# Kernel tuning notes

Hardware: AMD Instinct MI355X
Metric: run time of the kernel (lower is better)

The kernel has to match this reference:

```python
"""One inference step of a hybrid flow-matching backbone (2 trunk layers) serving two request groups with shared weights.

Each layer: adaLN-modulated RMSNorm -> ONE combined input projection whose columns feed three parallel mixers
(A: grouped-query attention with per-head RMS-normalised q/k and 2-D axial rotary on latent tokens, 128-query blocks;
 B: bidirectional S5 complex-diagonal state-space layer over 16-channel groups with a GLU;
 C: 2-D neighbourhood attention over the latent grid with a learned 2-D relative-position bias) plus per-branch
sigmoid gate logits; each branch is projected to D_MODEL, gated per channel, summed, then ONE output projection;
gated residual add; adaLN-modulated RMSNorm -> SwiGLU FFN -> gated residual add. Final RMSNorm.
Context tokens (modulated by c_ctx) read only context tokens; latent tokens (modulated by c) read all cached context
keys/values in the same softmax and start their scans from the cached final context scan states.

Inputs:
  x_prompt     (BATCH, SEQ, D_MODEL)             context tokens of new requests
  x_sample     (DEC_BATCH, DEC_SEQ, D_MODEL)     noisy latent tokens (grid rows = DEC_SEQ // GRID_W)
  c            (DEC_BATCH, D_MODEL)              conditioning vector of the denoising requests
  cache_ga_k   (DEC_BATCH, DEPTH, PAST_LEN, N_KV_A, HEAD_DIM)     mixer-A context keys (RMS-normed, no rotary)
  cache_ga_v   (DEC_BATCH, DEPTH, PAST_LEN, N_KV_A, HEAD_DIM)     mixer-A context values
  cache_na_k   (DEC_BATCH, DEPTH, PAST_LEN, N_HEADS_C, HEAD_DIM)  mixer-C context keys
  cache_na_v   (DEC_BATCH, DEPTH, PAST_LEN, N_HEADS_C, HEAD_DIM)  mixer-C context values
  state_ssm    (DEC_BATCH, DEPTH, 2 [fwd,bwd], 2 [re,im], SSM_GROUPS, SSM_STATE)  final context scan states
  c_ctx        (D_MODEL,)                        learned constant conditioning of context tokens
  weights stacked with a leading DEPTH axis, final_g (D_MODEL,)
Outputs (tuple):
  y_prompt   (BATCH, SEQ, D_MODEL)
  y_sample   (DEC_BATCH, DEC_SEQ, D_MODEL)
  new_ga_k   (BATCH, DEPTH, SEQ, N_KV_A, HEAD_DIM)
  new_ga_v   (BATCH, DEPTH, SEQ, N_KV_A, HEAD_DIM)
  new_na_k   (BATCH, DEPTH, SEQ, N_HEADS_C, HEAD_DIM)
  new_na_v   (BATCH, DEPTH, SEQ, N_HEADS_C, HEAD_DIM)
  new_ssm    (BATCH, DEPTH, 2, 2, SSM_GROUPS, SSM_STATE)
"""
import math
import jax, jax.numpy as jnp
from jax import lax
import numpy as np

D_MODEL = 1024
BATCH = 16
SEQ = 256
DEPTH = 2
DEC_BATCH = 4
DEC_SEQ = 2048
PAST_LEN = 256

GRID_W = 64
HEAD_DIM = 64
N_HEADS_A = 8
N_KV_A = 2
REP_A = N_HEADS_A // N_KV_A
N_HEADS_C = 4
SSM_WIDTH = 256
SSM_GROUP = 16
SSM_GROUPS = SSM_WIDTH // SSM_GROUP
SSM_STATE = 64
NA_WIN_R = 8
NA_WIN_C = 16
Q_BLOCK = 128
D_FF = -(-8 * D_MODEL // (3 * 256)) * 256
ROPE_THETA = 10000.0
ROT_HALF = HEAD_DIM // 2
ROT_FREQS = ROT_HALF // 2
WIDTH_A = N_HEADS_A * HEAD_DIM
KV_WIDTH_A = N_KV_A * HEAD_DIM
WIDTH_C = N_HEADS_C * HEAD_DIM
N_BRANCH = 3
IN_WIDTH = WIDTH_A + 2 * KV_WIDTH_A + SSM_WIDTH + 3 * WIDTH_C + N_BRANCH * D_MODEL
EPS = 1e-6


F32 = jnp.float32


def rms_norm(x, g):
    x32 = x.astype(F32)
    y = x32 * lax.rsqrt(jnp.mean(x32 * x32, axis=-1, keepdims=True) + EPS) * g.astype(F32)
    return y.astype(x.dtype)


def adaln(cvec, lp):
    m = jax.nn.silu(cvec) @ lp["w_mod"] + lp["b_mod"]
    return jnp.split(m, 6, axis=-1)


def modulate(h, shift, scale):
    return h * (1 + scale[:, None, :]) + shift[:, None, :]


def axial_rope_tables(L):
    t = jnp.arange(L)
    row = (t // GRID_W).astype(F32)
    col = (t % GRID_W).astype(F32)
    inv = 1.0 / (ROPE_THETA ** (jnp.arange(ROT_FREQS, dtype=F32) / ROT_FREQS))
    ar = row[:, None] * inv[None]
    ac = col[:, None] * inv[None]
    return jnp.cos(ar), jnp.sin(ar), jnp.cos(ac), jnp.sin(ac)


def _rot(xs, cos, sin):
    x1, x2 = xs[..., :ROT_FREQS], xs[..., ROT_FREQS:]
    return jnp.concatenate([x1 * cos - x2 * sin, x2 * cos + x1 * sin], axis=-1)


def apply_axial_rope(x, tables):
    cr, sr, cc, sc = tables
    shp = (x.shape[1],) + (1,) * (x.ndim - 3) + (ROT_FREQS,)
    cr, sr, cc, sc = (a.reshape(shp) for a in (cr, sr, cc, sc))
    x32 = x.astype(F32)
    out = jnp.concatenate([_rot(x32[..., :ROT_HALF], cr, sr), _rot(x32[..., ROT_HALF:], cc, sc)], axis=-1)
    return out.astype(x.dtype)


def blocked_attention(q, k, v):
    bsz, lq, g, r, hd = q.shape
    nb = lq // Q_BLOCK
    qb = jnp.moveaxis(q.reshape(bsz, nb, Q_BLOCK, g, r, hd), 1, 0)
    scale = HEAD_DIM ** -0.5

    def block(qi):
        s = jnp.einsum('bqgrd,bkgd->bgrqk', qi, k).astype(F32) * scale
        p = jax.nn.softmax(s, axis=-1).astype(v.dtype)
        return jnp.einsum('bgrqk,bkgd->bqgrd', p, v)

    o = lax.map(block, qb)
    return jnp.moveaxis(o, 0, 1).reshape(bsz, lq, g, r, hd)


def neighborhood_attention(q, k, v, ck, cv, bias_table):
    bsz, L, H, hd = q.shape
    rows = L // GRID_W
    wr = min(NA_WIN_R, rows)
    wc = NA_WIN_C
    nw = wr * wc
    t = jnp.arange(L)
    r = t // GRID_W
    col = t % GRID_W
    rs = jnp.clip(r - wr // 2, 0, rows - wr)
    cs = jnp.clip(col - wc // 2, 0, GRID_W - wc)
    kr = rs[:, None] + jnp.arange(wr)[None]
    kc = cs[:, None] + jnp.arange(wc)[None]
    idx = (kr[:, :, None] * GRID_W + kc[:, None, :]).reshape(L, nw)
    dr = kr - r[:, None] + (NA_WIN_R - 1)
    dc = kc - col[:, None] + (NA_WIN_C - 1)
    bias = bias_table[:, dr[:, :, None], dc[:, None, :]].reshape(H, L, nw)
    nb = L // Q_BLOCK
    qb = jnp.moveaxis(q.reshape(bsz, nb, Q_BLOCK, H, hd), 1, 0)
    ib = idx.reshape(nb, Q_BLOCK, nw)
    bb = jnp.moveaxis(bias.reshape(H, nb, Q_BLOCK, nw), 1, 0)
    scale = HEAD_DIM ** -0.5

    def block(args):
        qi, ii, bi = args
        kg = jnp.take(k, ii, axis=1)
        vg = jnp.take(v, ii, axis=1)
        s_loc = jnp.einsum('bqhd,bqwhd->bhqw', qi, kg).astype(F32) * scale + bi[None].astype(F32)
        s_ctx = jnp.einsum('bqhd,bkhd->bhqk', qi, ck).astype(F32) * scale
        p = jax.nn.softmax(jnp.concatenate([s_loc, s_ctx], axis=-1), axis=-1).astype(v.dtype)
        return (jnp.einsum('bhqw,bqwhd->bqhd', p[..., :nw], vg)
                + jnp.einsum('bhqk,bkhd->bqhd', p[..., nw:], cv))

    o = lax.map(block, (qb, ib, bb))
    return jnp.moveaxis(o, 0, 1).reshape(bsz, L, H, hd)


def _scan_combine(e1, e2):
    a1, b1 = e1
    a2, b2 = e2
    return a1 * a2, a2 * b1 + b2


def ssm_scan(u32, lam_re, lam_im, log_step, b_re, b_im, c_re, c_im, h0, reverse):
    step = jnp.exp(log_step.astype(F32))
    lam = lax.complex(lam_re.astype(F32), lam_im.astype(F32))
    lam_bar = jnp.exp(lam * step[:, None])
    b = lax.complex(b_re.astype(F32), b_im.astype(F32))
    b_bar = ((lam_bar - 1) / lam)[..., None] * b
    cmat = lax.complex(c_re.astype(F32), c_im.astype(F32))
    bu = jnp.einsum('blgc,gpc->blgp', u32.astype(jnp.complex64), b_bar)
    if reverse:
        bu = jnp.flip(bu, axis=1)
    bu = bu.at[:, 0].add(lam_bar[None] * h0)
    a = jnp.broadcast_to(lam_bar, bu.shape)
    _, h = lax.associative_scan(_scan_combine, (a, bu), axis=1)
    h_final = h[:, -1]
    if reverse:
        h = jnp.flip(h, axis=1)
    y = jnp.real(jnp.einsum('blgp,gcp->blgc', h, cmat))
    return y, h_final


def s5_mixer(u, lp, state):
    bsz, L, _ = u.shape
    u32 = u.astype(F32).reshape(bsz, L, SSM_GROUPS, SSM_GROUP)
    st = state.astype(F32)
    ys, finals = [], []
    for d in range(2):
        h0 = lax.complex(st[:, d, 0], st[:, d, 1])
        y, hf = ssm_scan(u32, lp["ssm_lam_re"][d], lp["ssm_lam_im"][d], lp["ssm_log_step"][d],
                         lp["ssm_b_re"][d], lp["ssm_b_im"][d], lp["ssm_c_re"][d], lp["ssm_c_im"][d],
                         h0, reverse=(d == 1))
        ys.append(y)
        finals.append(jnp.stack([jnp.real(hf), jnp.imag(hf)], axis=1))
    y = (ys[0] + ys[1]).reshape(bsz, L, SSM_WIDTH) + lp["ssm_d"].astype(F32) * u32.reshape(bsz, L, SSM_WIDTH)
    y = jax.nn.gelu(y)
    y = y * jax.nn.sigmoid(y @ lp["ssm_w_glu"].astype(F32))
    return y.astype(u.dtype), jnp.stack(finals, axis=1)


def project_inputs(h, lp):
    bsz, L, _ = h.shape
    p = h @ lp["w_in"]
    sizes = [WIDTH_A, KV_WIDTH_A, KV_WIDTH_A, SSM_WIDTH, WIDTH_C, WIDTH_C, WIDTH_C]
    offs = [int(o) for o in np.cumsum(sizes)]
    qa, ka, va, u, qc, kc, vc, g = jnp.split(p, offs, axis=-1)
    qa = rms_norm(qa.reshape(bsz, L, N_KV_A, REP_A, HEAD_DIM), lp["qn_g"])
    ka = rms_norm(ka.reshape(bsz, L, N_KV_A, HEAD_DIM), lp["kn_g"])
    va = va.reshape(bsz, L, N_KV_A, HEAD_DIM)
    qc = qc.reshape(bsz, L, N_HEADS_C, HEAD_DIM)
    kc = kc.reshape(bsz, L, N_HEADS_C, HEAD_DIM)
    vc = vc.reshape(bsz, L, N_HEADS_C, HEAD_DIM)
    g = g.reshape(bsz, L, N_BRANCH, D_MODEL)
    return qa, ka, va, u, qc, kc, vc, g


def merge_branches(oa, ob, oc, g, lp):
    bsz, L = oa.shape[:2]
    gs = jax.nn.sigmoid(g)
    merged = (gs[:, :, 0] * (oa.reshape(bsz, L, WIDTH_A) @ lp["w_br_a"])
              + gs[:, :, 1] * (ob @ lp["w_br_b"])
              + gs[:, :, 2] * (oc.reshape(bsz, L, WIDTH_C) @ lp["w_br_c"]))
    return merged @ lp["w_out"]


def swiglu(h, lp):
    gu = h @ lp["w_ffn_gu"]
    gt, up = jnp.split(gu, 2, axis=-1)
    return (jax.nn.silu(gt) * up) @ lp["w_ffn_d"]


def trunk_layer(x, cvec, lp, mix_fn):
    sh1, sc1, gt1, sh2, sc2, gt2 = adaln(cvec, lp)
    h = modulate(rms_norm(x, lp["norm1_g"]), sh1, sc1)
    qa, ka, va, u, qc, kc, vc, g = project_inputs(h, lp)
    oa, ob, oc, aux = mix_fn(qa, ka, va, u, qc, kc, vc)
    x = x + gt1[:, None, :] * merge_branches(oa, ob, oc, g, lp)
    h2 = modulate(rms_norm(x, lp["norm2_g"]), sh2, sc2)
    x = x + gt2[:, None, :] * swiglu(h2, lp)
    return x, aux


def setup_inputs(seed: int = 0) -> dict:
    key = jax.random.key(seed)
    ks = iter(jax.random.split(key, 48))
    nrm = lambda shape, s=1.0: jax.random.normal(next(ks), shape, F32) * s
    D = D_MODEL
    n_idx = jnp.arange(SSM_STATE, dtype=F32)
    inp = {}
    inp["x_prompt"] = nrm((BATCH, SEQ, D))
    inp["x_sample"] = nrm((DEC_BATCH, DEC_SEQ, D))
    inp["c"] = nrm((DEC_BATCH, D))
    inp["cache_ga_k"] = nrm((DEC_BATCH, DEPTH, PAST_LEN, N_KV_A, HEAD_DIM))
    inp["cache_ga_v"] = nrm((DEC_BATCH, DEPTH, PAST_LEN, N_KV_A, HEAD_DIM))
    inp["cache_na_k"] = nrm((DEC_BATCH, DEPTH, PAST_LEN, N_HEADS_C, HEAD_DIM))
    inp["cache_na_v"] = nrm((DEC_BATCH, DEPTH, PAST_LEN, N_HEADS_C, HEAD_DIM))
    inp["state_ssm"] = nrm((DEC_BATCH, DEPTH, 2, 2, SSM_GROUPS, SSM_STATE), 0.1)
    inp["c_ctx"] = nrm((D,))
    inp["w_mod"] = nrm((DEPTH, D, 6 * D), 0.5 * D ** -0.5)
    inp["b_mod"] = nrm((DEPTH, 6 * D), 0.02)
    inp["norm1_g"] = 1.0 + nrm((DEPTH, D), 0.01)
    inp["w_in"] = nrm((DEPTH, D, IN_WIDTH), D ** -0.5)
    inp["qn_g"] = 1.0 + nrm((DEPTH, HEAD_DIM), 0.01)
    inp["kn_g"] = 1.0 + nrm((DEPTH, HEAD_DIM), 0.01)
    inp["ssm_lam_re"] = -0.5 + nrm((DEPTH, 2, SSM_GROUPS, SSM_STATE), 0.01)
    inp["ssm_lam_im"] = math.pi * n_idx + nrm((DEPTH, 2, SSM_GROUPS, SSM_STATE), 0.01)
    inp["ssm_log_step"] = jax.random.uniform(next(ks), (DEPTH, 2, SSM_GROUPS), F32,
                                             minval=math.log(1e-3), maxval=math.log(1e-1))
    inp["ssm_b_re"] = nrm((DEPTH, 2, SSM_GROUPS, SSM_STATE, SSM_GROUP), (2 * SSM_GROUP) ** -0.5)
    inp["ssm_b_im"] = nrm((DEPTH, 2, SSM_GROUPS, SSM_STATE, SSM_GROUP), (2 * SSM_GROUP) ** -0.5)
    inp["ssm_c_re"] = nrm((DEPTH, 2, SSM_GROUPS, SSM_GROUP, SSM_STATE), SSM_STATE ** -0.5)
    inp["ssm_c_im"] = nrm((DEPTH, 2, SSM_GROUPS, SSM_GROUP, SSM_STATE), SSM_STATE ** -0.5)
    inp["ssm_d"] = nrm((DEPTH, SSM_WIDTH))
    inp["ssm_w_glu"] = nrm((DEPTH, SSM_WIDTH, SSM_WIDTH), SSM_WIDTH ** -0.5)
    inp["na_bias"] = nrm((DEPTH, N_HEADS_C, 2 * NA_WIN_R - 1, 2 * NA_WIN_C - 1), 0.02)
    inp["w_br_a"] = nrm((DEPTH, WIDTH_A, D), WIDTH_A ** -0.5)
    inp["w_br_b"] = nrm((DEPTH, SSM_WIDTH, D), SSM_WIDTH ** -0.5)
    inp["w_br_c"] = nrm((DEPTH, WIDTH_C, D), WIDTH_C ** -0.5)
    inp["w_out"] = nrm((DEPTH, D, D), D ** -0.5)
    inp["norm2_g"] = 1.0 + nrm((DEPTH, D), 0.01)
    inp["w_ffn_gu"] = nrm((DEPTH, D, 2 * D_FF), D ** -0.5)
    inp["w_ffn_d"] = nrm((DEPTH, D_FF, D), D_FF ** -0.5)
    inp["final_g"] = 1.0 + nrm((D,), 0.01)
    return inp


def reference(x_prompt, x_sample, c, cache_ga_k, cache_ga_v, cache_na_k, cache_na_v, state_ssm, c_ctx,
              w_mod, b_mod, norm1_g, w_in, qn_g, kn_g, ssm_lam_re, ssm_lam_im, ssm_log_step,
              ssm_b_re, ssm_b_im, ssm_c_re, ssm_c_im, ssm_d, ssm_w_glu, na_bias,
              w_br_a, w_br_b, w_br_c, w_out, norm2_g, w_ffn_gu, w_ffn_d, final_g):
    def layer_params(i):
        return dict(w_mod=w_mod[i], b_mod=b_mod[i], norm1_g=norm1_g[i], w_in=w_in[i], qn_g=qn_g[i],
                    kn_g=kn_g[i], ssm_lam_re=ssm_lam_re[i], ssm_lam_im=ssm_lam_im[i],
                    ssm_log_step=ssm_log_step[i], ssm_b_re=ssm_b_re[i], ssm_b_im=ssm_b_im[i],
                    ssm_c_re=ssm_c_re[i], ssm_c_im=ssm_c_im[i], ssm_d=ssm_d[i], ssm_w_glu=ssm_w_glu[i],
                    na_bias=na_bias[i], w_br_a=w_br_a[i], w_br_b=w_br_b[i], w_br_c=w_br_c[i],
                    w_out=w_out[i], norm2_g=norm2_g[i], w_ffn_gu=w_ffn_gu[i], w_ffn_d=w_ffn_d[i])

    xp = x_prompt
    bp = xp.shape[0]
    cvec_ctx = c_ctx[None, :]
    zero_state = jnp.zeros((bp, 2, 2, SSM_GROUPS, SSM_STATE), F32)
    ga_k, ga_v, na_k, na_v, ssm_st = [], [], [], [], []
    for i in range(DEPTH):
        lp = layer_params(i)

        def ctx_mix(qa, ka, va, u, qc, kc, vc, lp=lp):
            oa = blocked_attention(qa, ka, va)
            ob, st = s5_mixer(u, lp, zero_state)
            oc = blocked_attention(qc[:, :, :, None, :], kc, vc)[:, :, :, 0, :]
            return oa, ob, oc, (ka, va, kc, vc, st)

        xp, (ka_i, va_i, kc_i, vc_i, st_i) = trunk_layer(xp, cvec_ctx, lp, ctx_mix)
        ga_k.append(ka_i)
        ga_v.append(va_i)
        na_k.append(kc_i)
        na_v.append(vc_i)
        ssm_st.append(st_i)
    y_prompt = rms_norm(xp, final_g)
    new_ga_k = jnp.stack(ga_k, axis=1)
    new_ga_v = jnp.stack(ga_v, axis=1)
    new_na_k = jnp.stack(na_k, axis=1)
    new_na_v = jnp.stack(na_v, axis=1)
    new_ssm = jnp.stack(ssm_st, axis=1)

    xs = x_sample
    rope = axial_rope_tables(xs.shape[1])
    for i in range(DEPTH):
        lp = layer_params(i)
        cka, cva = cache_ga_k[:, i], cache_ga_v[:, i]
        ckc, cvc = cache_na_k[:, i], cache_na_v[:, i]
        st0 = state_ssm[:, i]

        def lat_mix(qa, ka, va, u, qc, kc, vc, lp=lp, cka=cka, cva=cva, ckc=ckc, cvc=cvc, st0=st0):
            qr = apply_axial_rope(qa, rope)
            kr = apply_axial_rope(ka, rope)
            oa = blocked_attention(qr, jnp.concatenate([cka.astype(kr.dtype), kr], axis=1),
                                   jnp.concatenate([cva.astype(va.dtype), va], axis=1))
            ob, _ = s5_mixer(u, lp, st0)
            oc = neighborhood_attention(qc, kc, vc, ckc.astype(kc.dtype), cvc.astype(vc.dtype), lp["na_bias"])
            return oa, ob, oc, None

        xs, _ = trunk_layer(xs, c, lp, lat_mix)
    y_sample = rms_norm(xs, final_g)

    return (y_prompt, y_sample, new_ga_k, new_ga_v, new_na_k, new_na_v, new_ssm)
```

## Files before the change

### kernel.hip

```cpp
#include <hip/hip_runtime.h>
#include <hip/hip_cooperative_groups.h>
#include <hip/hip_bf16.h>
#include <cstdio>
#include <cstdint>
namespace cg = cooperative_groups;

#ifndef MK_MULTI
#define MK_MULTI 0
#endif

namespace pg8 {
#define PG8_LAS __attribute__((address_space(3)))
typedef unsigned short bf16_t;
typedef short bf16x8 __attribute__((ext_vector_type(8)));
typedef float f32x4 __attribute__((ext_vector_type(4)));
typedef unsigned u32x4 __attribute__((ext_vector_type(4)));
constexpr int BM = 256, BK = 64, HALF = 128, HTB = HALF * BK * 2  , STAGE_BYTES = 8 * HTB, NXCD = 8, WGM = 8;

__host__ __device__ __forceinline__ int lds_byte(int r, int c) { const int st = (r >> 4) * 2 + (c >> 5), rr = r & 15, cc = c & 31, ob = rr * 64 + cc * 2; return st * 1024 + (ob ^ (((ob >> 9) & 1) << 5)); }
__host__ __device__ __forceinline__ void stage_rc(int b, int& R, int& C) { const int st = b / 1024, sb = b % 1024, swz = sb ^ (((sb >> 9) & 1) << 5); R = (st >> 1) * 16 + swz / 64; C = (st & 1) * 32 + (swz % 64) / 2; }
__host__ __device__ __forceinline__ int perm32(int rho) { const int n = rho >> 4, i = rho & 15; return 8 * (i >> 2) + 4 * n + (i & 3); }

struct Unit { int pm, pn; };
struct Gemm { const bf16_t* A; const bf16_t* Bt; int M, N, K; };

struct StaticOrder {
    int nM, nN, nwg, G, c;
    __host__ __device__ void init(int M, int N, int G_, int c_) { nM = M / BM; nN = N / BM; nwg = nM * nN; G = G_; c = c_; }
    __host__ __device__ bool next(int i, Unit& u) const {
        const long L = (long)i * G + c; if (L >= nwg) return false;
        int wgid = (int)L; { const int q = nwg / NXCD, r = nwg % NXCD, xcd = wgid % NXCD, off = wgid / NXCD; wgid = (xcd < r ? xcd * (q + 1) : r * (q + 1) + (xcd - r) * q) + off; }
        const int nig = WGM * nN, gid = wgid / nig, fm = gid * WGM, gsz = (nM - fm) < WGM ? (nM - fm) : WGM;
        u.pm = fm + ((wgid % nig) % gsz); u.pn = (wgid % nig) / gsz; return true;
    }
    __device__ __forceinline__ void a_ready(const Unit&) const {}
    __device__ __forceinline__ void done(const Unit&) const {}
};

__device__ __forceinline__ unsigned cvt_pk_bf16(float lo, float hi) { unsigned r; asm volatile("v_cvt_pk_bf16_f32 %0, %1, %2" : "=v"(r) : "v"(lo), "v"(hi)); return r; }
typedef float f32x2 __attribute__((ext_vector_type(2)));
template <class Epi, class Sched, bool ALIGN_EPI = false, bool SP2 = false>
__device__ __forceinline__ void gemm_phase(PG8_LAS unsigned char* lds, const Gemm g, const Sched& S, const Epi& E, const int wid) {
    int lane; asm volatile("v_mbcnt_lo_u32_b32 %0, -1, 0\n\tv_mbcnt_hi_u32_b32 %0, -1, %0" : "=v"(lane)); const int tid = wid * 64 + lane, wr = wid >> 2, wc = wid & 3, fr = lane & 15, fq = lane >> 4;
    const int K = g.K, nt = K / BK;
    unsigned voffA[2], voffB[2];
#pragma unroll
    for (int i = 0; i < 2; ++i) { int R, C; stage_rc(tid * 16 + i * 8192, R, C); const int Rb = Epi::PERM ? ((R & ~31) + perm32(R & 31)) : R;
        voffA[i] = (unsigned)(R * K + C) * 2u; voffB[i] = (unsigned)(Rb * K + C) * 2u; }
    const size_t kstep = (size_t)(BK * 2);
    const size_t hstep = (size_t)HALF * K * 2;
    const size_t tstep = 2 * hstep;
    const unsigned ldsw = (unsigned)wid * 1024u;
    const int aoff = lds_byte(wr * 64 + fr, fq * 8), boff = lds_byte(wc * 32 + fr, fq * 8);
#define PG8_SA(b, h) (((b) * 2 + (h)) * HTB)
#define PG8_SB(b, h) ((4 + (b) * 2 + (h)) * HTB)
#define PG8_STAGE(bufoff, gbase, voff) do { _Pragma("unroll") for (int _i = 0; _i < 2; ++_i) \
        __builtin_amdgcn_global_load_lds((const unsigned*)((const char*)(gbase) + (voff)[_i]), (PG8_LAS unsigned*)(lds + (bufoff) + ldsw + _i * 8192), 16, 0, 0); } while (0)
#define PG8_LDA(dst, b, h) do { _Pragma("unroll") for (int m = 0; m < 4; ++m) _Pragma("unroll") for (int k = 0; k < 2; ++k) dst[m][k] = *(const PG8_LAS bf16x8*)(lds + PG8_SA(b, h) + aoff + m * 2048 + k * 1024); } while (0)
#define PG8_LDB(dst, b, h) do { _Pragma("unroll") for (int n = 0; n < 2; ++n) _Pragma("unroll") for (int k = 0; k < 2; ++k) dst[n][k] = *(const PG8_LAS bf16x8*)(lds + PG8_SB(b, h) + boff + n * 2048 + k * 1024); } while (0)
#define PG8_MMA(ai, bj, At, Bt) do { __builtin_amdgcn_s_setprio(1); _Pragma("unroll") for (int m = 0; m < 4; ++m) _Pragma("unroll") for (int n = 0; n < 2; ++n) _Pragma("unroll") for (int k = 0; k < 2; ++k) \
        acc[ai][bj][m][n] = __builtin_amdgcn_mfma_f32_16x16x32_bf16(Bt[n][k], At[m][k], acc[ai][bj][m][n], 0, 0, 0); __builtin_amdgcn_s_setprio(0); } while (0)
#define PG8_WAIT_V(n) asm volatile("s_waitcnt vmcnt(" #n ")" ::: "memory")
#define PG8_WAIT_L(n) asm volatile("s_waitcnt lgkmcnt(" #n ")" ::: "memory")
#define PG8_BAR __builtin_amdgcn_s_barrier()
#define PG8_SCHED __builtin_amdgcn_sched_barrier(0)
    Unit cur, nxt; int ui = 0;
    if (!S.next(0, cur)) return;
    f32x4 acc[2][2][4][2];
#pragma unroll
    for (int a = 0; a < 2; ++a)
#pragma unroll
        for (int b = 0; b < 2; ++b)
#pragma unroll
            for (int m = 0; m < 4; ++m)
#pragma unroll
                for (int n = 0; n < 2; ++n) acc[a][b][m][n] = (f32x4){0.f, 0.f, 0.f, 0.f};
    bf16x8 At[4][2], B0[2][2], B1[2][2];
    const char* cA = (const char*)g.A + (size_t)cur.pm * tstep; const char* cB = (const char*)g.Bt + (size_t)cur.pn * tstep;
    S.a_ready(cur);
    if constexpr (SP2) {
        PG8_STAGE(PG8_SB(0, 0), cB, voffB); PG8_STAGE(PG8_SB(0, 1), cB + hstep, voffB); PG8_STAGE(PG8_SA(0, 0), cA, voffA); PG8_STAGE(PG8_SA(0, 1), cA + hstep, voffA);
        if (wr == 1) PG8_BAR;
        PG8_WAIT_V(2); PG8_BAR;
        PG8_STAGE(PG8_SB(1, 0), cB + kstep, voffB); PG8_STAGE(PG8_SA(1, 0), cA + kstep, voffA); PG8_STAGE(PG8_SB(1, 1), cB + hstep + kstep, voffB);
        PG8_WAIT_V(6); PG8_BAR;
    } else {
        PG8_STAGE(PG8_SB(0, 0), cB, voffB); PG8_STAGE(PG8_SA(0, 0), cA, voffA); PG8_STAGE(PG8_SB(0, 1), cB + hstep, voffB); PG8_STAGE(PG8_SA(0, 1), cA + hstep, voffA);
        if (wr == 1) PG8_BAR;
        PG8_WAIT_V(4); PG8_BAR;
        PG8_STAGE(PG8_SB(1, 0), cB + kstep, voffB); PG8_STAGE(PG8_SA(1, 0), cA + kstep, voffA); PG8_STAGE(PG8_SB(1, 1), cB + hstep + kstep, voffB);
        PG8_WAIT_V(6); PG8_BAR;
    }
    for (;;) {
        const bool has_next = S.next(ui + 1, nxt);
        const char* nA = has_next ? (const char*)g.A + (size_t)nxt.pm * tstep : cA; const char* nB = has_next ? (const char*)g.Bt + (size_t)nxt.pn * tstep : cB;
        for (int t = 0; t < nt; t += 2) {
            const bool last = (t == nt - 2);
            const char* a1 = cA + (size_t)(t + 1) * kstep;
            const char* a2 = last ? nA : cA + (size_t)(t + 2) * kstep; const char* b2 = last ? nB : cB + (size_t)(t + 2) * kstep;
            const char* a3 = a2 + kstep; const char* b3 = b2 + kstep;
            if (last && has_next) S.a_ready(nxt);
            if constexpr (SP2) {
            PG8_LDB(B0, 0, 0); PG8_LDB(B1, 0, 1); PG8_SCHED; PG8_LDA(At, 0, 0); PG8_STAGE(PG8_SA(1, 1), a1 + hstep, voffA);
            PG8_WAIT_V(8); PG8_WAIT_L(0); PG8_BAR; PG8_MMA(0, 0, At, B0); PG8_MMA(0, 1, At, B1); PG8_BAR; PG8_SCHED;
            PG8_LDA(At, 0, 1); PG8_STAGE(PG8_SB(0, 0), b2, voffB); PG8_STAGE(PG8_SB(0, 1), b2 + hstep, voffB); PG8_STAGE(PG8_SA(0, 0), a2, voffA);
            PG8_WAIT_V(8); PG8_WAIT_L(0); PG8_BAR; PG8_MMA(1, 0, At, B0); PG8_MMA(1, 1, At, B1); PG8_BAR; PG8_SCHED;
            PG8_LDB(B0, 1, 0); PG8_LDB(B1, 1, 1); PG8_SCHED; PG8_LDA(At, 1, 0); PG8_STAGE(PG8_SA(0, 1), a2 + hstep, voffA);
            PG8_WAIT_V(8); PG8_WAIT_L(0); PG8_BAR; PG8_MMA(0, 0, At, B0); PG8_MMA(0, 1, At, B1); PG8_BAR; PG8_SCHED;
            PG8_LDA(At, 1, 1); PG8_STAGE(PG8_SB(1, 0), b3, voffB); PG8_STAGE(PG8_SB(1, 1), b3 + hstep, voffB); PG8_STAGE(PG8_SA(1, 0), a3, voffA);
            PG8_WAIT_V(8); PG8_WAIT_L(0); PG8_BAR; PG8_MMA(1, 0, At, B0); PG8_MMA(1, 1, At, B1); PG8_BAR; PG8_SCHED;
            } else {
            PG8_LDB(B0, 0, 0); PG8_SCHED; PG8_LDA(At, 0, 0); PG8_STAGE(PG8_SA(1, 1), a1 + hstep, voffA);
            PG8_WAIT_L(8); PG8_BAR; PG8_WAIT_L(0); PG8_MMA(0, 0, At, B0); PG8_BAR; PG8_SCHED;
            PG8_LDB(B1, 0, 1); PG8_STAGE(PG8_SB(0, 0), b2, voffB);
            PG8_BAR; PG8_WAIT_L(0); PG8_MMA(0, 1, At, B1); PG8_BAR;
            PG8_LDA(At, 0, 1); PG8_STAGE(PG8_SA(0, 0), a2, voffA);
            PG8_BAR; PG8_WAIT_L(0); PG8_MMA(1, 0, At, B0); PG8_BAR; PG8_SCHED;
            PG8_STAGE(PG8_SB(0, 1), b2 + hstep, voffB);
            PG8_WAIT_V(6); PG8_BAR; PG8_MMA(1, 1, At, B1); PG8_BAR;
            PG8_LDB(B0, 1, 0); PG8_SCHED; PG8_LDA(At, 1, 0); PG8_STAGE(PG8_SA(0, 1), a2 + hstep, voffA);
            PG8_WAIT_L(8); PG8_BAR; PG8_WAIT_L(0); PG8_MMA(0, 0, At, B0); PG8_BAR; PG8_SCHED;
            PG8_LDB(B1, 1, 1); PG8_STAGE(PG8_SB(1, 0), b3, voffB);
            PG8_BAR; PG8_WAIT_L(0); PG8_MMA(0, 1, At, B1); PG8_BAR;
            PG8_LDA(At, 1, 1); PG8_STAGE(PG8_SA(1, 0), a3, voffA);
            PG8_BAR; PG8_WAIT_L(0); PG8_MMA(1, 0, At, B0); PG8_BAR; PG8_SCHED;
            PG8_STAGE(PG8_SB(1, 1), b3 + hstep, voffB);
            PG8_WAIT_V(6); PG8_BAR; PG8_MMA(1, 1, At, B1); PG8_BAR;
            }
        }
        if constexpr (ALIGN_EPI) { if (wr == 0) PG8_BAR; }
        if constexpr (!Epi::AFTER_DRAIN) { E(acc, cur, wr, wc, fr, fq); S.done(cur); }
        if (!has_next) break;
#pragma unroll
        for (int a = 0; a < 2; ++a)
#pragma unroll
            for (int b = 0; b < 2; ++b)
#pragma unroll
                for (int m = 0; m < 4; ++m)
#pragma unroll
                    for (int n = 0; n < 2; ++n) acc[a][b][m][n] = (f32x4){0.f, 0.f, 0.f, 0.f};
        cur = nxt; cA = nA; cB = nB; ++ui;
        if constexpr (ALIGN_EPI) { if (wr == 1) PG8_BAR; }
    }
    PG8_WAIT_V(0);
    if constexpr (!ALIGN_EPI) { if (wr == 0) PG8_BAR; }
    PG8_BAR;
    if constexpr (Epi::AFTER_DRAIN) { E.fused(acc, cur, wr, wc, fr, fq, lds, wid, lane); S.done(cur); }
#undef PG8_SA
#undef PG8_SB
#undef PG8_STAGE
#undef PG8_LDA
#undef PG8_LDB
#undef PG8_MMA
#undef PG8_WAIT_V
#undef PG8_WAIT_L
#undef PG8_BAR
#undef PG8_SCHED
}
}

#define LAS __attribute__((address_space(3)))
typedef unsigned short bf16;
typedef short bf16x8 __attribute__((ext_vector_type(8)));
typedef short s16x4 __attribute__((ext_vector_type(4)));
typedef float f32x4 __attribute__((ext_vector_type(4)));
typedef float f32x16 __attribute__((ext_vector_type(16)));
typedef unsigned u32x4 __attribute__((ext_vector_type(4)));
typedef unsigned u32x2 __attribute__((ext_vector_type(2)));
typedef float f32x2_t __attribute__((ext_vector_type(2)));
typedef __bf16 bf16x2_t __attribute__((ext_vector_type(2)));

constexpr int M_TOK = 12288, M_CTX = 4096, DM = 1024, NIN = 4864, DFF = 2816, NGU = 5632;
constexpr float EPS = 1e-6f, LOG2E = 1.4426950408889634f, C2 = 0.125f * 1.4426950408889634f;
constexpr size_t MiB = 1u << 20;
constexpr size_t WS_ROPE = 0, WS_QKG = 16384, WS_BAR = 32768, WS_MOD = 65536, WS_SSMF = 512 * 1024, WS_CKAK = 1 * MiB, WS_CKAV = 1 * MiB + 512 * 1024, WS_CKCK = 2 * MiB, WS_CKCV = 3 * MiB;
constexpr size_t WS_W = 4 * MiB;
constexpr size_t W_IN = WS_W, W_BRA = W_IN + 2ull * NIN * DM * 2, W_BRB = W_BRA + 2ull * DM * 512 * 2, W_BRC = W_BRB + 2ull * DM * 256 * 2, W_OUT = W_BRC + 2ull * DM * 256 * 2,
                 W_GU = W_OUT + 2ull * DM * DM * 2, W_FD = W_GU + 2ull * NGU * DM * 2, W_GLU = W_FD + 2ull * DM * DFF * 2, W_END = W_GLU + 2ull * 256 * 256 * 2;
constexpr size_t WS_H = 65 * MiB;
constexpr size_t WS_QKVU = 89 * MiB;
constexpr size_t WS_QA = WS_QKVU, WS_KA = WS_QA + 12 * MiB, WS_VA = WS_KA + 3 * MiB, WS_U = WS_VA + 3 * MiB, WS_QC = WS_U + 12 * MiB, WS_KC = WS_QC + 6 * MiB, WS_VC = WS_KC + 6 * MiB;
constexpr size_t WS_GATES = 137 * MiB;
constexpr size_t WS_OA = 209 * MiB, WS_OB = 221 * MiB, WS_OC = 227 * MiB, WS_PAR = 233 * MiB, WS_END = 235 * MiB;
constexpr int P_N1G = 0, P_N2G = 2048, P_FING = 4096, P_SSM0 = 5120, P_LAMR = 37888, P_LAMI = 41984, P_LSTEP = 46080, P_BRE = 46144, P_BIM = 111680, P_CRE = 177216, P_CIM = 242752, P_SSMD = 308288, P_NAB = 308800;
static_assert(W_END <= WS_H, "weights fit");
constexpr size_t O_YP = 0, O_YS = 4194304, O_GAK = 12582912, O_GAV = 13631488, O_NAK = 14680064, O_NAV = 16777216, O_SSM = 18874368;
constexpr int LDS_BYTES = 147456;

__device__ __forceinline__ unsigned cvtpk(float lo, float hi) { f32x2_t v = {lo, hi}; bf16x2_t b = __builtin_convertvector(v, bf16x2_t); return __builtin_bit_cast(unsigned, b); }
__device__ __forceinline__ float bf2f(unsigned b) { return __uint_as_float(b << 16); }
__device__ __forceinline__ float sigmoidf_(float v) { return 1.0f / (1.0f + __expf(-v)); }
template <int K> __device__ __forceinline__ float xor_shfl(float v) {
    return __uint_as_float((unsigned)__builtin_amdgcn_ds_swizzle((int)__float_as_uint(v), (K << 10) | 0x1F));
}
__device__ __forceinline__ float sum_xor32(float v) { auto rr = __builtin_amdgcn_permlane32_swap(__float_as_uint(v), __float_as_uint(v), false, false); return __uint_as_float(rr[0]) + __uint_as_float(rr[1]); }
__device__ __forceinline__ float wave_sum(float v) {
    v += xor_shfl<1>(v); v += xor_shfl<2>(v); v += xor_shfl<4>(v); v += xor_shfl<8>(v); v += xor_shfl<16>(v);
    return sum_xor32(v);
}
__device__ __forceinline__ int crow(int r, int hi) { return (r & 3) + 8 * (r >> 2) + 4 * hi; }
__device__ __forceinline__ int clampi(int v, int lo, int hi) { return v < lo ? lo : (v > hi ? hi : v); }
#define FRESH_LANE() ({ int l__; asm volatile("v_mbcnt_lo_u32_b32 %0, -1, 0\n\tv_mbcnt_hi_u32_b32 %0, -1, %0" : "=v"(l__)); l__; })
#ifndef DBG_SSM
#define DBG_SSM 1.0f
#endif
#ifndef DBG_GAK
#define DBG_GAK 1.0f
#endif
#ifndef DBG_GAV
#define DBG_GAV 1.0f
#endif
#define VM_WAIT0() asm volatile("s_waitcnt vmcnt(0)" ::: "memory")

#define XB_TMO      128
#define XB_XCNT(j)  (256  + 64 * (j))
#define XB_XSUB(j)  (1280 + 64 * (j))
#define XB_XGEN(j)  (2304 + 64 * (j))
#define XB_TOP      3328
#define XB_TOPGEN   3392
#define XCD_BAR_WORDS 3456
#define XB_SPIN_CAP (1u << 18)

__device__ __forceinline__ unsigned xb_ld(unsigned* p)              { return __hip_atomic_load(p, __ATOMIC_RELAXED, __HIP_MEMORY_SCOPE_AGENT); }
__device__ __forceinline__ unsigned xb_add(unsigned* p, unsigned v) { return __hip_atomic_fetch_add(p, v, __ATOMIC_RELAXED, __HIP_MEMORY_SCOPE_AGENT); }
__device__ __forceinline__ unsigned xb_xcc_id() { return (unsigned)__builtin_amdgcn_s_getreg((3 << 11) | 20) & 0xFu; }
#define XB_SPIN(cond, bar) do { unsigned _sp = 0; while (cond) { __builtin_amdgcn_s_sleep(1); \
    if ((++_sp & 255u) == 0u) { if (xb_ld(&(bar)[XB_TMO])) break; if (_sp > XB_SPIN_CAP) { atomicAdd(&(bar)[XB_TMO], 1u); break; } } } } while (0)

struct XcdBarrier {
    unsigned* bar; unsigned x;
    volatile LAS unsigned* st;
};

__device__ __forceinline__ XcdBarrier xcd_barrier_post(unsigned* bar, volatile LAS unsigned* st) {
    XcdBarrier b; b.bar = bar; b.x = xb_xcc_id(); b.st = st;
    if (threadIdx.x == 0) (void)xb_add(&bar[XB_XCNT(b.x)], 1u);
    return b;
}
__device__ __forceinline__ void xcd_barrier_complete(unsigned* bar, unsigned x, unsigned& nloc, unsigned& nx) {
    const unsigned G = gridDim.x * gridDim.y * gridDim.z;
    unsigned sum, cnt, mine, sp = 0u;
    for (;;) {
        sum = 0u; cnt = 0u; mine = 0u;
#pragma unroll
        for (unsigned j = 0; j < 16; ++j) { const unsigned c = xb_ld(&bar[XB_XCNT(j)]); sum += c; cnt += (c > 0u) ? 1u : 0u; mine = (j == x) ? c : mine; }
        if (sum == G) break;
        __builtin_amdgcn_s_sleep(1);
        if ((++sp & 255u) == 0u) { if (xb_ld(&bar[XB_TMO])) break; if (sp > XB_SPIN_CAP) { atomicAdd(&bar[XB_TMO], 1u); break; } }
    }
    nloc = mine > 0u ? mine : 1u; nx = cnt > 0u ? cnt : 1u;
}

__device__ __forceinline__ void xcd_barrier(const XcdBarrier& b) {
    asm volatile("s_waitcnt vmcnt(0)" ::: "memory");
    __syncthreads();
    if (threadIdx.x == 0) {
        unsigned* bar = b.bar;
        __builtin_amdgcn_s_waitcnt(0);
        unsigned nloc = b.st[0], nx = b.st[1];
        if (nloc == 0u) { xcd_barrier_complete(bar, b.x, nloc, nx); b.st[0] = nloc; b.st[1] = nx; }
        const unsigned old = xb_add(&bar[XB_XSUB(b.x)], 1u);
        const unsigned gen = old / nloc;
        if (old + 1u == (gen + 1u) * nloc) {
            __builtin_amdgcn_fence(__ATOMIC_RELEASE, "agent");
            asm volatile("s_waitcnt vmcnt(0)" ::: "memory");
            const unsigned og = xb_add(&bar[XB_TOP], 1u);
            const unsigned tg = og / nx;
            if (og + 1u == (tg + 1u) * nx) xb_add(&bar[XB_TOPGEN], 1u);
            else XB_SPIN(xb_ld(&bar[XB_TOPGEN]) == tg, bar);
            __builtin_amdgcn_fence(__ATOMIC_ACQUIRE, "agent");
            xb_add(&bar[XB_XGEN(b.x)], 1u);
            asm volatile("s_waitcnt vmcnt(0)" ::: "memory");
        } else {
            XB_SPIN(xb_ld(&bar[XB_XGEN(b.x)]) == gen, bar);
            __builtin_amdgcn_fence(__ATOMIC_ACQUIRE, "agent");
            asm volatile("s_waitcnt vmcnt(0)" ::: "memory");
        }
    }
    __syncthreads();
}
using pg8::Unit;
struct EpiIn {
    static constexpr bool PERM = false, AFTER_DRAIN = false;
    unsigned char* ws; float* out; int layer;
    __device__ __forceinline__ void operator()(const f32x4 (&acc)[2][2][4][2], const Unit& u, int wr, int wc, int fr_, int fq_) const {
        const int ln_ = FRESH_LANE(), fr = ln_ & 15, fq = ln_ >> 4;
        const int pn = u.pn; const bool ctx = u.pm < 16;
        const int rb = u.pm * 256 + wr * 64 + fr;
        if (pn >= 7) {
#pragma unroll
            for (int ai = 0; ai < 2; ++ai)
#pragma unroll
                for (int m = 0; m < 4; ++m) {
                    const int row = rb + ai * 128 + m * 16;
                    bf16* gp = (bf16*)(ws + WS_GATES) + (size_t)row * 3072 + (pn - 7) * 256 + 64 * wc + 4 * fq;
#pragma unroll
                    for (int bj = 0; bj < 2; ++bj)
#pragma unroll
                        for (int n = 0; n < 2; ++n) { const f32x4 v = acc[ai][bj][m][n]; u32x2 w; w.x = cvtpk(sigmoidf_(v[0]), sigmoidf_(v[1])); w.y = cvtpk(sigmoidf_(v[2]), sigmoidf_(v[3])); *(u32x2*)(gp + 32 * bj + 16 * n) = w; }
                }
        } else if (pn == 3) {
#pragma unroll
            for (int ai = 0; ai < 2; ++ai)
#pragma unroll
                for (int m = 0; m < 4; ++m) {
                    const int row = rb + ai * 128 + m * 16;
                    float* up = (float*)(ws + WS_U) + (size_t)row * 256 + 64 * wc + 4 * fq;
#pragma unroll
                    for (int bj = 0; bj < 2; ++bj)
#pragma unroll
                        for (int n = 0; n < 2; ++n) *(f32x4*)(up + 32 * bj + 16 * n) = acc[ai][bj][m][n];
                }
        } else if (pn >= 4) {
            bf16* base = (bf16*)(ws + (pn == 4 ? WS_QC : (pn == 5 ? WS_KC : WS_VC)));
            const float sc = pn == 4 ? C2 : 1.0f;
            float* ob = out + (pn == 5 ? O_NAK : O_NAV);
#pragma unroll
            for (int ai = 0; ai < 2; ++ai)
#pragma unroll
                for (int m = 0; m < 4; ++m) {
                    const int row = rb + ai * 128 + m * 16;
                    int b, t; size_t hrow;
                    if (ctx) { b = row >> 8; t = row & 255; hrow = (size_t)(b * 4 + wc) * 256 + t; } else { const int r2 = row - 4096; b = r2 >> 11; t = r2 & 2047; hrow = (size_t)4096 * 4 + (size_t)(b * 4 + wc) * 2048 + t; }
                    bf16* dp = base + hrow * 64 + 4 * fq;
#pragma unroll
                    for (int bj = 0; bj < 2; ++bj)
#pragma unroll
                        for (int n = 0; n < 2; ++n) { const f32x4 v = acc[ai][bj][m][n] * sc; u32x2 w; w.x = cvtpk(v[0], v[1]); w.y = cvtpk(v[2], v[3]); *(u32x2*)(dp + 32 * bj + 16 * n) = w; }
                    if (ctx && pn >= 5) { float* op = ob + ((size_t)(b * 2 + layer) * 256 + t) * 256 + wc * 64 + 4 * fq;
#pragma unroll
                        for (int bj = 0; bj < 2; ++bj)
#pragma unroll
                            for (int n = 0; n < 2; ++n) *(f32x4*)(op + 32 * bj + 16 * n) = acc[ai][bj][m][n]; }
                }
        } else {
            const bool isQ = pn < 2, isV = (pn == 2 && wc >= 2);
            const int h = isQ ? 4 * pn + wc : (wc & 1);
            const float* gsrc = (const float*)(ws + WS_QKG) + (layer * 2 + (isQ ? 0 : 1)) * 64 + 4 * fq;
            f32x4 gg[2][2];
#pragma unroll
            for (int bj = 0; bj < 2; ++bj)
#pragma unroll
                for (int n = 0; n < 2; ++n) gg[bj][n] = *(const f32x4*)(gsrc + 32 * bj + 16 * n);
            bf16* base = (bf16*)(ws + (isQ ? WS_QA : (isV ? WS_VA : WS_KA)));
            const int nh = isQ ? 8 : 2;
            float* ob = out + (isV ? O_GAV : O_GAK);
#pragma unroll
            for (int ai = 0; ai < 2; ++ai)
#pragma unroll
                for (int m = 0; m < 4; ++m) {
                    const int row = rb + ai * 128 + m * 16;
                    f32x4 v[2][2];
#pragma unroll
                    for (int bj = 0; bj < 2; ++bj)
#pragma unroll
                        for (int n = 0; n < 2; ++n) v[bj][n] = acc[ai][bj][m][n];
                    if (!isV) {
                        float ss = 0.f;
#pragma unroll
                        for (int bj = 0; bj < 2; ++bj)
#pragma unroll
                            for (int n = 0; n < 2; ++n) ss += (v[bj][n][0] * v[bj][n][0] + v[bj][n][1] * v[bj][n][1]) + (v[bj][n][2] * v[bj][n][2] + v[bj][n][3] * v[bj][n][3]);
                        ss += xor_shfl<16>(ss); ss = sum_xor32(ss);
                        const float rstd = rsqrtf(ss * (1.0f / 64.0f) + EPS);
#pragma unroll
                        for (int bj = 0; bj < 2; ++bj)
#pragma unroll
                            for (int n = 0; n < 2; ++n) v[bj][n] = v[bj][n] * rstd * gg[bj][n];
                    }
                    int b, t; size_t hrow;
                    if (ctx) { b = row >> 8; t = row & 255; hrow = (size_t)(b * nh + h) * 256 + t; }
                    else {
                        const int r2 = row - 4096; b = r2 >> 11; t = r2 & 2047; hrow = (size_t)4096 * nh + (size_t)(b * nh + h) * 2048 + t;
                        if (!isV) {
#pragma unroll
                            for (int bj = 0; bj < 2; ++bj) {
                                const int pos = bj ? (t & 63) : (t >> 6);
                                const float* tp = (const float*)(ws + WS_ROPE) + (pos * 16 + 4 * fq) * 2;
                                const f32x4 c01 = *(const f32x4*)tp, c23 = *(const f32x4*)(tp + 4);
                                const f32x4 cs = {c01[0], c01[2], c23[0], c23[2]}, sn = {c01[1], c01[3], c23[1], c23[3]};
                                const f32x4 x1 = v[bj][0], x2 = v[bj][1];
                                v[bj][0] = x1 * cs - x2 * sn; v[bj][1] = x2 * cs + x1 * sn;
                            }
                        }
                    }
                    if (ctx && !isQ) { float* op = ob + ((size_t)(b * 2 + layer) * 256 + t) * 128 + h * 64 + 4 * fq;
#pragma unroll
                        for (int bj = 0; bj < 2; ++bj)
#pragma unroll
                            for (int n = 0; n < 2; ++n) *(f32x4*)(op + 32 * bj + 16 * n) = v[bj][n] * (isV ? DBG_GAV : DBG_GAK); }
                    const float sc = isQ ? C2 : 1.0f;
                    bf16* dp = base + hrow * 64 + 4 * fq;
#pragma unroll
                    for (int bj = 0; bj < 2; ++bj)
#pragma unroll
                        for (int n = 0; n < 2; ++n) { const f32x4 x = v[bj][n] * sc; u32x2 w; w.x = cvtpk(x[0], x[1]); w.y = cvtpk(x[2], x[3]); *(u32x2*)(dp + 32 * bj + 16 * n) = w; }
                }
        }
        VM_WAIT0();
    }
};

struct EpiRes {
    static constexpr bool PERM = false, AFTER_DRAIN = false;
    const float* xc; const float* xl; float* xo; const float* mod;
    __device__ __forceinline__ void operator()(const f32x4 (&acc)[2][2][4][2], const Unit& u, int wr, int wc, int fr_, int fq_) const {
        const int ln_ = FRESH_LANE(), fr = ln_ & 15, fq = ln_ >> 4;
        const int cv = u.pm < 16 ? 0 : 1 + ((u.pm - 16) >> 3);
        const int col0 = u.pn * 256 + wc * 32 + 4 * fq;
        f32x4 gv[2][2];
#pragma unroll
        for (int bj = 0; bj < 2; ++bj)
#pragma unroll
            for (int n = 0; n < 2; ++n) gv[bj][n] = *(const f32x4*)(mod + cv * 6144 + col0 + bj * 128 + n * 16);
#pragma unroll
        for (int ai = 0; ai < 2; ++ai)
#pragma unroll
            for (int m = 0; m < 4; ++m) {
                const int row = u.pm * 256 + ai * 128 + wr * 64 + m * 16 + fr;
                const float* xs = row < 4096 ? xc + (size_t)row * 1024 : xl + (size_t)(row - 4096) * 1024;
                float* xd = xo + (size_t)row * 1024;
#pragma unroll
                for (int bj = 0; bj < 2; ++bj)
#pragma unroll
                    for (int n = 0; n < 2; ++n) { const int c = col0 + bj * 128 + n * 16; const f32x4 xv = *(const f32x4*)(xs + c); *(f32x4*)(xd + c) = xv + gv[bj][n] * acc[ai][bj][m][n]; }
                asm volatile("" ::: "memory");
            }
        VM_WAIT0();
    }
};

struct EpiSwiglu {
    static constexpr bool PERM = false, AFTER_DRAIN = false;
    bf16* ACT;
    __device__ __forceinline__ void operator()(const f32x4 (&acc)[2][2][4][2], const Unit& u, int wr, int wc, int fr_, int fq_) const {
        const int ln_ = FRESH_LANE(), fr = ln_ & 15, fq = ln_ >> 4;
#pragma unroll
        for (int ai = 0; ai < 2; ++ai)
#pragma unroll
            for (int m = 0; m < 4; ++m) {
                const int row = u.pm * 256 + ai * 128 + wr * 64 + m * 16 + fr;
                bf16* ap = ACT + (size_t)row * DFF + u.pn * 128 + wc * 32 + 4 * fq;
#pragma unroll
                for (int n = 0; n < 2; ++n) { const f32x4 g = acc[ai][0][m][n], up = acc[ai][1][m][n]; f32x4 r;
#pragma unroll
                    for (int i = 0; i < 4; ++i) r[i] = g[i] * sigmoidf_(g[i]) * up[i];
                    u32x2 w; w.x = cvtpk(r[0], r[1]); w.y = cvtpk(r[2], r[3]); *(u32x2*)(ap + 16 * n) = w; }
                asm volatile("" ::: "memory");
            }
        VM_WAIT0();
    }
};

struct EpiGlu {
    static constexpr bool PERM = false, AFTER_DRAIN = false;
    bf16* OB;
    __device__ __forceinline__ void operator()(const f32x4 (&acc)[2][2][4][2], const Unit& u, int wr, int wc, int fr_, int fq_) const {
        const int ln_ = FRESH_LANE(), fr = ln_ & 15, fq = ln_ >> 4;
#pragma unroll
        for (int ai = 0; ai < 2; ++ai)
#pragma unroll
            for (int m = 0; m < 4; ++m) {
                const int row = u.pm * 256 + ai * 128 + wr * 64 + m * 16 + fr;
                bf16* p = OB + (size_t)row * 256 + wc * 32 + 4 * fq;
#pragma unroll
                for (int bj = 0; bj < 2; ++bj)
#pragma unroll
                    for (int n = 0; n < 2; ++n) { bf16* q = p + bj * 128 + n * 16; const u32x2 yv = *(const u32x2*)q; const f32x4 a = acc[ai][bj][m][n];
                        const float y0 = bf2f(yv.x & 0xffffu), y1 = bf2f(yv.x >> 16), y2 = bf2f(yv.y & 0xffffu), y3 = bf2f(yv.y >> 16);
                        u32x2 w; w.x = cvtpk(y0 * sigmoidf_(a[0]), y1 * sigmoidf_(a[1])); w.y = cvtpk(y2 * sigmoidf_(a[2]), y3 * sigmoidf_(a[3])); *(u32x2*)q = w; }
                asm volatile("" ::: "memory");
            }
        VM_WAIT0();
    }
};

template <int MODE> struct EpiBr {
    static constexpr bool PERM = false, AFTER_DRAIN = false;
    const bf16* G; float* MF; bf16* MG;
    __device__ __forceinline__ void operator()(const f32x4 (&acc)[2][2][4][2], const Unit& u, int wr, int wc, int fr_, int fq_) const {
        const int ln_ = FRESH_LANE(), fr = ln_ & 15, fq = ln_ >> 4;
        const int col0 = u.pn * 256 + wc * 32 + 4 * fq;
#pragma unroll
        for (int ai = 0; ai < 2; ++ai)
#pragma unroll
            for (int m = 0; m < 4; ++m) {
                const int row = u.pm * 256 + ai * 128 + wr * 64 + m * 16 + fr;
#pragma unroll
                for (int bj = 0; bj < 2; ++bj)
#pragma unroll
                    for (int n = 0; n < 2; ++n) { const int c = col0 + bj * 128 + n * 16; const u32x2 gv = *(const u32x2*)(G + (size_t)row * 3072 + c); const f32x4 a = acc[ai][bj][m][n];
                        f32x4 r = {bf2f(gv.x & 0xffffu) * a[0], bf2f(gv.x >> 16) * a[1], bf2f(gv.y & 0xffffu) * a[2], bf2f(gv.y >> 16) * a[3]};
#ifdef DBG_ZERO_BR
                        if (MODE == DBG_ZERO_BR) r = r * 0.0f;
#endif
                        float* mp = MF + (size_t)row * 1024 + c;
                        if (MODE >= 1) r = r + *(const f32x4*)mp;
                        if (MODE <= 1) *(f32x4*)mp = r;
                        else { u32x2 w; w.x = cvtpk(r[0], r[1]); w.y = cvtpk(r[2], r[3]); *(u32x2*)(MG + (size_t)row * 1024 + c) = w; } }
                asm volatile("" ::: "memory");
            }
        VM_WAIT0();
    }
};

namespace att {
constexpr int SLOTB = 8192, LDS_K = 0, LDS_V = 16384, LDS_WS = 32768, LDS_OST = 34816, LDS_BIAS = 67584;
constexpr float THR = 8.0f;
#define SBAR() __builtin_amdgcn_sched_barrier(0)
__device__ __forceinline__ void glds16(const void* gsrc, unsigned lds_dst) { unsigned keep;
    asm volatile("s_mov_b32 %0, m0\n\ts_mov_b32 m0, %2\n\ts_nop 0\n\tglobal_load_lds_dwordx4 %1, off\n\ts_mov_b32 m0, %0" : "=&s"(keep) : "v"(gsrc), "s"(lds_dst) : "memory"); }
#define WAIT_BAR0() asm volatile("s_waitcnt vmcnt(0) lgkmcnt(0)\n\ts_barrier" ::: "memory")
typedef LAS const char* lds_cptr;
__device__ __forceinline__ void qkt(f32x16& p0, f32x16& p1, lds_cptr kb, const bf16x8* qr, const f32x16& negm) {
#pragma unroll
    for (int d0 = 0; d0 < 4; ++d0) {
        const bf16x8 b0 = *(const LAS bf16x8*)(kb + d0 * 2048);
        const bf16x8 b1 = *(const LAS bf16x8*)(kb + d0 * 2048 + 512);
        if (d0 == 0) { p0 = __builtin_amdgcn_mfma_f32_32x32x16_bf16(b0, qr[0], negm, 0, 0, 0); p1 = __builtin_amdgcn_mfma_f32_32x32x16_bf16(b1, qr[0], negm, 0, 0, 0); }
        else { p0 = __builtin_amdgcn_mfma_f32_32x32x16_bf16(b0, qr[d0], p0, 0, 0, 0); p1 = __builtin_amdgcn_mfma_f32_32x32x16_bf16(b1, qr[d0], p1, 0, 0, 0); }
    }
}
__device__ __forceinline__ float rowmax(const f32x16& p0, const f32x16& p1) {
    float a = fmaxf(fmaxf(p0[0], p0[1]), p1[0]), b = fmaxf(fmaxf(p0[2], p0[3]), p1[1]); a = fmaxf(fmaxf(a, p1[2]), p1[3]);
#pragma unroll
    for (int r = 4; r < 16; r += 4) { a = fmaxf(fmaxf(a, p0[r]), p0[r + 1]); b = fmaxf(fmaxf(b, p0[r + 2]), p0[r + 3]); a = fmaxf(fmaxf(a, p1[r]), p1[r + 1]); b = fmaxf(fmaxf(b, p1[r + 2]), p1[r + 3]); }
    const float m = fmaxf(a, b);
    auto rr = __builtin_amdgcn_permlane32_swap(__float_as_uint(m), __float_as_uint(m), false, false);
    return fmaxf(__uint_as_float(rr[0]), __uint_as_float(rr[1]));
}
__device__ __forceinline__ void pv(f32x16* o, int vb, bf16x8 pa0, bf16x8 pa1, bf16x8 pa2, bf16x8 pa3) {
#pragma unroll
    for (int d0 = 0; d0 < 2; ++d0) { s16x4 lo[4], hi[4];
#pragma unroll
        for (int ks = 0; ks < 4; ++ks) {
            asm volatile("ds_read_b64_tr_b16 %0,%1 offset:%c2" : "=&v"(lo[ks]) : "v"(vb), "i"(d0 * 4096 + ks * 1024) : "memory");
            asm volatile("ds_read_b64_tr_b16 %0,%1 offset:%c2" : "=&v"(hi[ks]) : "v"(vb), "i"(d0 * 4096 + ks * 1024 + 512) : "memory"); }
        asm volatile("s_waitcnt lgkmcnt(0)" ::: "memory"); SBAR();
#define PK(k) (bf16x8){lo[k][0], lo[k][1], lo[k][2], lo[k][3], hi[k][0], hi[k][1], hi[k][2], hi[k][3]}
        o[d0] = __builtin_amdgcn_mfma_f32_32x32x16_bf16(pa0, PK(0), o[d0], 0, 0, 0);
        o[d0] = __builtin_amdgcn_mfma_f32_32x32x16_bf16(pa1, PK(1), o[d0], 0, 0, 0);
        o[d0] = __builtin_amdgcn_mfma_f32_32x32x16_bf16(pa2, PK(2), o[d0], 0, 0, 0);
        o[d0] = __builtin_amdgcn_mfma_f32_32x32x16_bf16(pa3, PK(3), o[d0], 0, 0, 0);
#undef PK
    }
}
template <bool NA>
__device__ __forceinline__ void attn_unit(const bf16* Qw, const bf16* Kc, const bf16* Vc, const bf16* Kl, const bf16* Vl, int NT,
                                          bf16* Ow, int opitch, char* shm, int qrow, int rlo, const float* biasg, const int wid) {
    const int lane = FRESH_LANE(), tid = wid * 64 + lane, r32 = lane & 31, hi = lane >> 5;
    const unsigned lds0 = (unsigned)(uintptr_t)shm;
    const lds_cptr shm3 = (lds_cptr)shm;
    LAS float* wsf = (LAS float*)(shm3 + LDS_WS) + wid * 64;
    LAS float* bias_s = (LAS float*)(shm3 + LDS_BIAS);
    if (NA) { if (tid < 465) bias_s[tid] = biasg[tid] * LOG2E; }
    const int koff = lane * 64 + wid * 8;
    const int voff = (16 * (wid & 3) + (lane >> 2)) * 64 + (wid >> 2) * 32 + (lane & 3) * 8;
    const unsigned kdst = lds0 + LDS_K + wid * 1024, vdst = lds0 + LDS_V + wid * 1024;
#define ATT_DMA(t, slot) do { const bf16* kt_ = (t) < 4 ? Kc + (t) * 4096 : Kl + ((t) - 4) * 4096; const bf16* vt_ = (t) < 4 ? Vc + (t) * 4096 : Vl + ((t) - 4) * 4096; \
        glds16(kt_ + koff, (unsigned)__builtin_amdgcn_readfirstlane(kdst + (slot))); glds16(vt_ + voff, (unsigned)__builtin_amdgcn_readfirstlane(vdst + (slot))); } while (0)
    ATT_DMA(0, 0);
    bf16x8 qr[4];
#pragma unroll
    for (int d0 = 0; d0 < 4; ++d0) qr[d0] = *(const bf16x8*)(Qw + (size_t)r32 * 64 + d0 * 16 + hi * 8);
    float mhat = 0.f, l_reg = 0.f; f32x16 o[2]; o[0] = f32x16{}; o[1] = f32x16{}; f32x16 negm = f32x16{};
    const lds_cptr kp0 = shm3 + LDS_K + hi * 1024 + r32 * 16;
    const int vb0 = (int)(lds0 + LDS_V) + ((lane >> 4) & 1) * 32 + (lane & 3) * 8 + (4 * hi + ((lane & 15) >> 2)) * 64;
    const int qc = (wid & 1) * 32 + r32, cs = clampi(qc - 8, 0, 48), rs = clampi(qrow - 4, 0, 24);
    for (int t = 0; t < NT; ++t) {
        WAIT_BAR0();
        const int slot = (t & 1) * SLOTB;
        if (t + 1 < NT) ATT_DMA(t + 1, SLOTB - slot);
        f32x16 p0, p1;
        qkt(p0, p1, kp0 + slot, qr, negm);
        if (NA && t >= 4) {
            const int kr = rlo + t - 4;
            if (kr < rs || kr >= rs + 8) {
#pragma unroll
                for (int r = 0; r < 16; ++r) { p0[r] = -INFINITY; p1[r] = -INFINITY; }
            } else {
                const LAS float* brow = bias_s + (kr - qrow + 7) * 31;
#pragma unroll
                for (int r = 0; r < 16; ++r) {
                    const int kc = crow(r, hi);
                    const int i0 = clampi(kc - qc + 15, 0, 30), i1 = clampi(kc + 32 - qc + 15, 0, 30);
                    const float b0 = brow[i0], b1 = brow[i1];
                    p0[r] = ((unsigned)(kc - cs) < 16u) ? p0[r] + b0 : -INFINITY;
                    p1[r] = ((unsigned)(kc + 32 - cs) < 16u) ? p1[r] + b1 : -INFINITY;
                }
            }
        }
        const float rm = rowmax(p0, p1);
        if (t == 0 || __any(rm > THR)) {
            const float dl = (t == 0) ? rm : fmaxf(rm, 0.f);
            mhat += dl;
#pragma unroll
            for (int r = 0; r < 16; ++r) { p0[r] -= dl; p1[r] -= dl; negm[r] = -mhat; }
            if (t > 0) {
                const float f = __builtin_amdgcn_exp2f(-dl); l_reg *= f;
                if (hi == 0) wsf[r32] = f;
                asm volatile("s_waitcnt lgkmcnt(0)" ::: "memory");
#pragma unroll
                for (int r = 0; r < 16; ++r) { const float fr_ = wsf[crow(r, hi)]; o[0][r] *= fr_; o[1][r] *= fr_; }
                asm volatile("s_waitcnt lgkmcnt(0)" ::: "memory");
            }
        }
        float sacc = 0.f;
#pragma unroll
        for (int r = 0; r < 16; ++r) { p0[r] = __builtin_amdgcn_exp2f(p0[r]); p1[r] = __builtin_amdgcn_exp2f(p1[r]); sacc += p0[r] + p1[r]; }
        l_reg += sacc;
        u32x4 pw0, pw1, pw2, pw3;
        pw0 = (u32x4){cvtpk(p0[0], p0[1]), cvtpk(p0[2], p0[3]), cvtpk(p0[4], p0[5]), cvtpk(p0[6], p0[7])};
        pw1 = (u32x4){cvtpk(p0[8], p0[9]), cvtpk(p0[10], p0[11]), cvtpk(p0[12], p0[13]), cvtpk(p0[14], p0[15])};
        pw2 = (u32x4){cvtpk(p1[0], p1[1]), cvtpk(p1[2], p1[3]), cvtpk(p1[4], p1[5]), cvtpk(p1[6], p1[7])};
        pw3 = (u32x4){cvtpk(p1[8], p1[9]), cvtpk(p1[10], p1[11]), cvtpk(p1[12], p1[13]), cvtpk(p1[14], p1[15])};
        SBAR();
        pv(o, vb0 + slot, __builtin_bit_cast(bf16x8, pw0), __builtin_bit_cast(bf16x8, pw1), __builtin_bit_cast(bf16x8, pw2), __builtin_bit_cast(bf16x8, pw3));
    }
    { auto rr = __builtin_amdgcn_permlane32_swap(__float_as_uint(l_reg), __float_as_uint(l_reg), false, false); l_reg = __uint_as_float(rr[0]) + __uint_as_float(rr[1]); }
    if (hi == 0) wsf[32 + r32] = l_reg; asm volatile("s_waitcnt lgkmcnt(0)" ::: "memory");
    float rli[16];
#pragma unroll
    for (int r = 0; r < 16; ++r) rli[r] = __builtin_amdgcn_rcpf(wsf[32 + crow(r, hi)]);
    { LAS bf16* stg = (LAS bf16*)(shm3 + LDS_OST) + wid * 2048;
#pragma unroll
      for (int r = 0; r < 16; ++r) { const int orow = crow(r, hi);
#pragma unroll
          for (int d0 = 0; d0 < 2; ++d0) stg[orow * 64 + d0 * 32 + r32] = (bf16)(cvtpk(o[d0][r] * rli[r], 0.f) & 0xffffu); }
      asm volatile("s_waitcnt lgkmcnt(0)" ::: "memory");
#pragma unroll
      for (int i = 0; i < 4; ++i) { const int row = i * 8 + (lane >> 3), ch = lane & 7; const u32x4 v = *(const LAS u32x4*)(stg + row * 64 + ch * 8); *(u32x4*)(Ow + (size_t)row * opitch + ch * 8) = v; } }
    asm volatile("s_waitcnt vmcnt(0) lgkmcnt(0)\n\ts_barrier" ::: "memory");
#undef ATT_DMA
}
#undef SBAR
#undef WAIT_BAR0
}

struct SsmArgs { const float *lam_re, *lam_im, *log_step, *b_re, *b_im, *c_re, *c_im;
                 const float* U; float* YF; float* YB; float* F; const float* h0; float* out_ssm; int layer; };
constexpr int SSM_PITCH = 132, SSM_WAVE_BYTES = 32 * SSM_PITCH * 4;
__device__ __forceinline__ void split8(const float* v, bf16x8& h, bf16x8& l) {
    unsigned hw[4], lw[4];
#pragma unroll
    for (int i = 0; i < 4; ++i) { const unsigned w = cvtpk(v[2 * i], v[2 * i + 1]); hw[i] = w; const float r0 = v[2 * i] - bf2f(w & 0xffffu), r1 = v[2 * i + 1] - bf2f(w >> 16); lw[i] = cvtpk(r0, r1); }
    h = __builtin_bit_cast(bf16x8, (u32x4){hw[0], hw[1], hw[2], hw[3]}); l = __builtin_bit_cast(bf16x8, (u32x4){lw[0], lw[1], lw[2], lw[3]});
}
__device__ __forceinline__ void ssm_unit(const SsmArgs& A, int mode, int b, int g, int d, int k, LAS float* buf) {
    const int lane = FRESH_LANE();
    const int hi = lane >> 5, l31 = lane & 31, fr = lane & 15, fq = lane >> 4;
    const int gd = d * 16 + g;
    const float step = expf(A.log_step[gd]);
    float ar[2], ai[2], cr[2], ci[2];
#pragma unroll
    for (int q = 0; q < 2; ++q) { const int p = l31 + 32 * q; const float lr = A.lam_re[gd * 64 + p], li = A.lam_im[gd * 64 + p];
        const float e = expf(lr * step); float s, c; sincosf(li * step, &s, &c); ar[q] = e * c; ai[q] = e * s;
        const float den = 1.0f / (lr * lr + li * li), xr = ar[q] - 1.0f; cr[q] = (xr * lr + ai[q] * li) * den; ci[q] = (ai[q] * lr - xr * li) * den; }
    float Bf[4][8];
#pragma unroll
    for (int q = 0; q < 2; ++q) { const int p = l31 + 32 * q; const float* br = A.b_re + ((size_t)gd * 64 + p) * 16; const float* bi = A.b_im + ((size_t)gd * 64 + p) * 16;
#pragma unroll
        for (int c4 = 0; c4 < 4; ++c4) { const f32x4 r = *(const f32x4*)(br + 4 * c4), im = *(const f32x4*)(bi + 4 * c4);
#pragma unroll
            for (int h2 = 0; h2 < 2; ++h2) { const float re_ = hi ? r[2 * h2 + 1] : r[2 * h2], im_ = hi ? im[2 * h2 + 1] : im[2 * h2];
                Bf[q][2 * c4 + h2] = cr[q] * re_ - ci[q] * im_; Bf[2 + q][2 * c4 + h2] = cr[q] * im_ + ci[q] * re_; } } }
    bf16x8 Cf[4];
#pragma unroll
    for (int ks = 0; ks < 4; ++ks) { const float* cp = (ks < 2 ? A.c_re : A.c_im) + ((size_t)gd * 16 + fr) * 64 + 32 * (ks & 1) + 8 * fq; const float sg = ks < 2 ? 1.0f : -1.0f;
        const f32x4 c0 = *(const f32x4*)cp * sg, c1 = *(const f32x4*)(cp + 4) * sg;
        Cf[ks] = __builtin_bit_cast(bf16x8, (u32x4){cvtpk(c0[0], c0[1]), cvtpk(c0[2], c0[3]), cvtpk(c1[0], c1[1]), cvtpk(c1[2], c1[3])}); }
    const float sar = hi ? ar[1] : ar[0], sai = hi ? ai[1] : ai[0];
    const int L = mode == 0 ? 256 : 2048; const int seqrow0 = mode == 0 ? b * 256 : 4096 + b * 2048;
    float hr = 0.f, hm = 0.f;
    if (mode == 2) {
        const size_t so = ((((size_t)(b * 2 + A.layer) * 2 + d) * 2) * 16 + g) * 64 + lane;
        hr = A.h0[so]; hm = A.h0[so + 16 * 64];
        float pr = sar, pi = sai;
#pragma unroll
        for (int i = 0; i < 8; ++i) { const float nr = pr * pr - pi * pi, ni = 2.0f * pr * pi; pr = nr; pi = ni; }
        for (int kk = 0; kk < k; ++kk) { const size_t fo = ((((size_t)(b * 16 + g) * 2 + d) * 8 + kk) * 2) * 64 + lane; const float fr_ = A.F[fo], fi_ = A.F[fo + 64];
            const float nr = pr * hr - pi * hm + fr_, ni = pr * hm + pi * hr + fi_; hr = nr; hm = ni; }
    }
    float* Y = A.YF + (size_t)d * ((size_t)M_TOK * 256);
#ifdef DBG_SSM_F32
    float dbre[16], dbim[16];
    { const float ccr = hi ? cr[1] : cr[0], cci = hi ? ci[1] : ci[0]; const float* br = A.b_re + ((size_t)gd * 64 + lane) * 16; const float* bi = A.b_im + ((size_t)gd * 64 + lane) * 16;
#pragma unroll
      for (int c = 0; c < 16; ++c) { dbre[c] = ccr * br[c] - cci * bi[c]; dbim[c] = ccr * bi[c] + cci * br[c]; } }
#endif
    for (int sc = 0; sc < 8; ++sc) {
        const int s0 = 256 * k + 32 * sc;
#ifdef DBG_SSM_F32
        for (int j = 0; j < 32; ++j) { const int s = s0 + j; const int t = d ? L - 1 - s : s; const float* up = A.U + (size_t)(seqrow0 + t) * 256 + g * 16; float a_r = 0.f, a_i = 0.f;
#pragma unroll
            for (int c = 0; c < 16; ++c) { const float uv = up[c]; a_r = fmaf(dbre[c], uv, a_r); a_i = fmaf(dbim[c], uv, a_i); }
            buf[j * SSM_PITCH + lane] = a_r; buf[j * SSM_PITCH + 64 + lane] = a_i; }
#else
        { const int s = s0 + l31; const int t = d ? L - 1 - s : s;
          const float* up = A.U + (size_t)(seqrow0 + t) * 256 + g * 16;
          float ua[8];
#pragma unroll
          for (int c4 = 0; c4 < 4; ++c4) { const f32x4 x = *(const f32x4*)(up + 4 * c4); ua[2 * c4] = hi ? x[1] : x[0]; ua[2 * c4 + 1] = hi ? x[3] : x[2]; }
#pragma unroll
          for (int n = 0; n < 4; ++n) { f32x16 D = f32x16{};
#pragma unroll
              for (int kk = 0; kk < 8; ++kk) D = __builtin_amdgcn_mfma_f32_32x32x2f32(ua[kk], Bf[n][kk], D, 0, 0, 0);
#pragma unroll
              for (int r = 0; r < 16; ++r) buf[crow(r, hi) * SSM_PITCH + 32 * n + l31] = D[r]; } }
#endif
#pragma unroll
        for (int j = 0; j < 32; ++j) { const float re = buf[j * SSM_PITCH + lane], im = buf[j * SSM_PITCH + 64 + lane];
            const float nr = fmaf(sar, hr, fmaf(-sai, hm, re)), ni = fmaf(sar, hm, fmaf(sai, hr, im)); hr = nr; hm = ni;
            if (mode != 1) { buf[j * SSM_PITCH + lane] = hr; buf[j * SSM_PITCH + 64 + lane] = hm; } }
        if (mode != 1) {
#pragma unroll
            for (int rt = 0; rt < 2; ++rt) { f32x4 acc = {0.f, 0.f, 0.f, 0.f};
#pragma unroll
                for (int ks = 0; ks < 4; ++ks) { const LAS float* hp = buf + (16 * rt + fr) * SSM_PITCH + 32 * ks + 8 * fq; const f32x4 h0 = *(const LAS f32x4*)hp, h1 = *(const LAS f32x4*)(hp + 4);
                    const bf16x8 ahh = __builtin_bit_cast(bf16x8, (u32x4){cvtpk(h0[0], h0[1]), cvtpk(h0[2], h0[3]), cvtpk(h1[0], h1[1]), cvtpk(h1[2], h1[3])});
                    acc = __builtin_amdgcn_mfma_f32_16x16x32_bf16(ahh, Cf[ks], acc, 0, 0, 0); }
#pragma unroll
                for (int r = 0; r < 4; ++r) { const int s = s0 + 16 * rt + 4 * fq + r; const int t = d ? L - 1 - s : s; Y[(size_t)(seqrow0 + t) * 256 + g * 16 + fr] = acc[r]; } }
        }
    }
    if (mode == 0) { const size_t so = ((((size_t)(b * 2 + A.layer) * 2 + d) * 2) * 16 + g) * 64 + lane; A.out_ssm[so] = hr * DBG_SSM; A.out_ssm[so + 16 * 64] = hm * DBG_SSM; }
    if (mode == 1) { const size_t fo = ((((size_t)(b * 16 + g) * 2 + d) * 8 + k) * 2) * 64 + lane; A.F[fo] = hr; A.F[fo + 64] = hm; }
}

__device__ __forceinline__ void norm_mod_rows(const float* xc, const float* xl, const float* g, const float* mod, int sh_off, int sc_off, bf16* H, int gw, int NGW, int lane) {
    for (int row = gw; row < M_TOK; row += NGW) {
        const float* xr = row < 4096 ? xc + (size_t)row * 1024 : xl + (size_t)(row - 4096) * 1024;
        const int cv = row < 4096 ? 0 : 1 + ((row - 4096) >> 11);
        f32x4 v[4]; float ss = 0.f;
#pragma unroll
        for (int j = 0; j < 4; ++j) { v[j] = *(const f32x4*)(xr + 4 * (lane + 64 * j)); ss += (v[j][0] * v[j][0] + v[j][1] * v[j][1]) + (v[j][2] * v[j][2] + v[j][3] * v[j][3]); }
        const float rstd = rsqrtf(wave_sum(ss) * (1.0f / 1024.0f) + EPS);
        const float* mp = mod + cv * 6144;
#pragma unroll
        for (int j = 0; j < 4; ++j) { const int c = 4 * (lane + 64 * j); const f32x4 gg = *(const f32x4*)(g + c), sc = *(const f32x4*)(mp + sc_off + c), sh = *(const f32x4*)(mp + sh_off + c);
            const f32x4 o = v[j] * rstd * gg * (sc + 1.0f) + sh; u32x2 w; w.x = cvtpk(o[0], o[1]); w.y = cvtpk(o[2], o[3]); *(u32x2*)(H + (size_t)row * 1024 + c) = w; }
    }
}
__device__ __forceinline__ void final_norm_rows(float* x, const float* g, int gw, int NGW, int lane) {
    for (int row = gw; row < M_TOK; row += NGW) {
        float* xr = x + (size_t)row * 1024;
        f32x4 v[4]; float ss = 0.f;
#pragma unroll
        for (int j = 0; j < 4; ++j) { v[j] = *(const f32x4*)(xr + 4 * (lane + 64 * j)); ss += (v[j][0] * v[j][0] + v[j][1] * v[j][1]) + (v[j][2] * v[j][2] + v[j][3] * v[j][3]); }
        const float rstd = rsqrtf(wave_sum(ss) * (1.0f / 1024.0f) + EPS);
#ifdef DBG_SCALE_S
        const float dsc = row >= 4096 ? DBG_SCALE_S : DBG_SCALE_P;
#else
        const float dsc = 1.0f;
#endif
#pragma unroll
        for (int j = 0; j < 4; ++j) { const int c = 4 * (lane + 64 * j); *(f32x4*)(xr + c) = v[j] * (rstd * dsc) * *(const f32x4*)(g + c); }
    }
}

__device__ __forceinline__ int maprow(int mode, int n) {
    if (mode == 1) { const int lc = n & 255; return (n & ~255) + 128 * ((lc >> 5) & 1) + 32 * (lc >> 6) + (lc & 31); }
    if (mode == 2) { if (n < DFF) return 256 * (n >> 7) + (n & 127); const int n2 = n - DFF; return 256 * (n2 >> 7) + 128 + (n2 & 127); }
    return n;
}
__device__ __forceinline__ void transpose_item(const float* W, int K, int N, bf16* WT, int mode, LAS float* scr, int item, int lane) {
    const int nblk = N / 32, kb = item / nblk, nb = item % nblk, k0 = 64 * kb, n0 = 32 * nb;
#pragma unroll 8
    for (int i = 0; i < 32; ++i) { const int kk = 2 * i + (lane >> 5); scr[kk * 33 + (lane & 31)] = W[(size_t)(k0 + kk) * N + n0 + (lane & 31)]; }
    asm volatile("s_waitcnt lgkmcnt(0)" ::: "memory");
    const int c = lane & 7;
#pragma unroll
    for (int j = 0; j < 4; ++j) { const int n = (lane >> 3) + 8 * j; const LAS float* s = scr + (8 * c) * 33 + n;
        u32x4 o; o.x = cvtpk(s[0 * 33], s[1 * 33]); o.y = cvtpk(s[2 * 33], s[3 * 33]); o.z = cvtpk(s[4 * 33], s[5 * 33]); o.w = cvtpk(s[6 * 33], s[7 * 33]);
        *(u32x4*)(WT + (size_t)maprow(mode, n0 + n) * K + k0 + 8 * c) = o; }
    asm volatile("s_waitcnt lgkmcnt(0)" ::: "memory");
}

struct Args { const float* in[33]; float* out; unsigned char* ws; int ph_lo, ph_hi; };
constexpr int N_PHASES = 22;

__global__ void __launch_bounds__(512, 2) mega_fwd(Args args) {
    extern __shared__ __attribute__((aligned(16))) unsigned char lds[];
    LAS unsigned char* L = (LAS unsigned char*)lds;
    cg::grid_group grid = cg::this_grid();
    unsigned* barw = (unsigned*)(args.ws + WS_BAR);
    volatile LAS unsigned* bst = (volatile LAS unsigned*)((LAS unsigned char*)lds + LDS_BYTES - 64);
    if (threadIdx.x == 0) { bst[0] = 0u; bst[1] = 0u; }
    if (blockIdx.x == 0) for (int i = threadIdx.x; i < XCD_BAR_WORDS; i += 512) barw[i] = 0u;
    __syncthreads();
    XcdBarrier xbar; xbar.bar = barw; xbar.x = 0; xbar.st = bst;
    const int wave0 = __builtin_amdgcn_readfirstlane(threadIdx.x >> 6);
#ifdef DBG_XSYNC
    for (int i = 0; i < DBG_XSYNC; ++i) grid.sync();
#endif
    for (int ph = args.ph_lo; ph < args.ph_hi; ++ph) {
        if (ph > args.ph_lo) { if (ph == args.ph_lo + 1) { grid.sync(); xbar = xcd_barrier_post(barw, bst); } else xcd_barrier(xbar); }
        int wave = wave0; asm volatile("" : "+s"(wave)); int G = gridDim.x; asm volatile("" : "+s"(G)); int bx = blockIdx.x; asm volatile("" : "+s"(bx));
    const int gw = bx * 8 + wave, NGW = G * 8;
    unsigned char* ws = args.ws; asm volatile("" : "+s"(ws)); float* out = args.out; asm volatile("" : "+s"(out));
    float* MOD = (float*)(ws + WS_MOD); float* ROPE = (float*)(ws + WS_ROPE);
    bf16* Hb = (bf16*)(ws + WS_H); float* YF = (float*)(ws + WS_H); float* YB = YF + (size_t)M_TOK * 256;
    bf16 *QA = (bf16*)(ws + WS_QA), *KA = (bf16*)(ws + WS_KA), *VA = (bf16*)(ws + WS_VA), *QC = (bf16*)(ws + WS_QC), *KC = (bf16*)(ws + WS_KC), *VC = (bf16*)(ws + WS_VC);
    float* Ub = (float*)(ws + WS_U); float* MF = (float*)(ws + WS_QKVU);
    bf16* GATES = (bf16*)(ws + WS_GATES); bf16* ACT = (bf16*)(ws + WS_GATES);
    bf16 *OA = (bf16*)(ws + WS_OA), *OB = (bf16*)(ws + WS_OB), *OC = (bf16*)(ws + WS_OC);
    bf16 *CKAK = (bf16*)(ws + WS_CKAK), *CKAV = (bf16*)(ws + WS_CKAV), *CKCK = (bf16*)(ws + WS_CKCK), *CKCV = (bf16*)(ws + WS_CKCV);
    float* SSMF = (float*)(ws + WS_SSMF);

        if (ph == 0) {
            const int lane = FRESH_LANE(), tid = wave * 64 + lane;
            LAS float* S = (LAS float*)(L + 69632);
            LAS float* red = (LAS float*)(L + 90112);
            if (bx < 192) {
                for (int i = tid; i < 5 * 1024; i += 512) { const int cv = i >> 10, kx = i & 1023; const float c = cv == 0 ? args.in[8][kx] : args.in[2][(cv - 1) * 1024 + kx]; S[i] = c / (1.0f + __expf(-c)); }
                __syncthreads();
                for (int item = bx; item < 192; item += G) {
                    const int l = item / 96, col = (item % 96) * 64 + lane;
                    const float* wp = args.in[9] + (size_t)l * 1024 * 6144 + col;
                    float a0 = 0.f, a1 = 0.f, a2 = 0.f, a3 = 0.f, a4 = 0.f;
#pragma unroll 16
                    for (int kk = 0; kk < 128; ++kk) { const int kx = wave * 128 + kk; const float w = wp[(size_t)kx * 6144];
                        a0 += S[kx] * w; a1 += S[1024 + kx] * w; a2 += S[2048 + kx] * w; a3 += S[3072 + kx] * w; a4 += S[4096 + kx] * w; }
                    red[(wave * 5 + 0) * 64 + lane] = a0; red[(wave * 5 + 1) * 64 + lane] = a1; red[(wave * 5 + 2) * 64 + lane] = a2; red[(wave * 5 + 3) * 64 + lane] = a3; red[(wave * 5 + 4) * 64 + lane] = a4;
                    __syncthreads();
                    if (wave < 5) { float s = args.in[10][l * 6144 + col];
#pragma unroll
                        for (int w8 = 0; w8 < 8; ++w8) s += red[(w8 * 5 + wave) * 64 + lane];
                        MOD[(l * 5 + wave) * 6144 + col] = s; }
                    __syncthreads();
                }
            }
            if (bx == G - 2 && tid < 256) { const int ll = tid >> 7, qk = (tid >> 6) & 1, e = tid & 63; ((float*)(ws + WS_QKG))[tid] = (qk ? args.in[14] : args.in[13])[ll * 64 + e]; }
            { const int gtid = bx * 512 + tid, NTH = G * 512;
#define CPY(idx, off, n) for (int i = gtid; i < (n) / 4; i += NTH) ((f32x4*)(ws + WS_PAR) + (off) / 4)[i] = ((const f32x4*)args.in[idx])[i];
              CPY(11, P_N1G, 2048) CPY(29, P_N2G, 2048) CPY(32, P_FING, 1024) CPY(7, P_SSM0, 32768) CPY(15, P_LAMR, 4096) CPY(16, P_LAMI, 4096) CPY(17, P_LSTEP, 64)
              CPY(18, P_BRE, 65536) CPY(19, P_BIM, 65536) CPY(20, P_CRE, 65536) CPY(21, P_CIM, 65536) CPY(22, P_SSMD, 512) CPY(24, P_NAB, 3720)
#undef CPY
            }
            if (bx == G - 1) { for (int i = tid; i < 1024; i += 512) { const int pos = i >> 4, f = i & 15; const float inv = 1.0f / powf(10000.0f, (float)f / 16.0f); const float ang = (float)pos * inv; ROPE[2 * i] = cosf(ang); ROPE[2 * i + 1] = sinf(ang); } }
            for (int it = bx * 512 + tid; it < 196608; it += G * 512) {
                const float* src; bf16* dst; int e;
                if (it < 65536) { const bool isv = it >= 32768; e = (it & 32767) * 8; const int d = e & 63, t = (e >> 6) & 255, h = (e >> 14) & 1, b = (e >> 15) & 3, l = e >> 17;
                    src = (isv ? args.in[4] : args.in[3]) + ((((size_t)(b * 2 + l) * 256 + t) * 2 + h) * 64 + d); dst = (isv ? CKAV : CKAK) + e; }
                else { const int i2 = it - 65536; const bool isv = i2 >= 65536; e = (i2 & 65535) * 8; const int d = e & 63, t = (e >> 6) & 255, h = (e >> 14) & 3, b = (e >> 16) & 3, l = e >> 18;
                    src = (isv ? args.in[6] : args.in[5]) + ((((size_t)(b * 2 + l) * 256 + t) * 4 + h) * 64 + d); dst = (isv ? CKCV : CKCK) + e; }
                const f32x4 a = *(const f32x4*)src, c = *(const f32x4*)(src + 4);
                *(u32x4*)dst = (u32x4){cvtpk(a[0], a[1]), cvtpk(a[2], a[3]), cvtpk(c[0], c[1]), cvtpk(c[2], c[3])};
            }
            LAS float* scr = (LAS float*)(L + wave * 8448);
            for (int it = gw; it < 15424; it += NGW) {
                const int l = it / 7712; int r = it % 7712;
                if (r < 2432) { transpose_item(args.in[12] + (size_t)l * DM * NIN, DM, NIN, (bf16*)(ws + W_IN) + (size_t)l * NIN * DM, 1, scr, r, lane); continue; } r -= 2432;
                if (r < 256) { transpose_item(args.in[25] + (size_t)l * 512 * DM, 512, DM, (bf16*)(ws + W_BRA) + (size_t)l * DM * 512, 0, scr, r, lane); continue; } r -= 256;
                if (r < 128) { transpose_item(args.in[26] + (size_t)l * 256 * DM, 256, DM, (bf16*)(ws + W_BRB) + (size_t)l * DM * 256, 0, scr, r, lane); continue; } r -= 128;
                if (r < 128) { transpose_item(args.in[27] + (size_t)l * 256 * DM, 256, DM, (bf16*)(ws + W_BRC) + (size_t)l * DM * 256, 0, scr, r, lane); continue; } r -= 128;
                if (r < 512) { transpose_item(args.in[28] + (size_t)l * DM * DM, DM, DM, (bf16*)(ws + W_OUT) + (size_t)l * DM * DM, 0, scr, r, lane); continue; } r -= 512;
                if (r < 2816) { transpose_item(args.in[30] + (size_t)l * DM * NGU, DM, NGU, (bf16*)(ws + W_GU) + (size_t)l * NGU * DM, 2, scr, r, lane); continue; } r -= 2816;
                if (r < 1408) { transpose_item(args.in[31] + (size_t)l * DFF * DM, DFF, DM, (bf16*)(ws + W_FD) + (size_t)l * DM * DFF, 0, scr, r, lane); continue; } r -= 1408;
                transpose_item(args.in[23] + (size_t)l * 256 * 256, 256, 256, (bf16*)(ws + W_GLU) + (size_t)l * 256 * 256, 0, scr, r, lane);
            }
            __syncthreads();
            continue;
        }
        const float* const PAR = (const float*)(ws + WS_PAR);
        if (ph == N_PHASES - 1) { const int lane = FRESH_LANE(); final_norm_rows(out, PAR + P_FING, gw, NGW, lane); continue; }
        const int l = (ph - 1) / 10, sp = (ph - 1) % 10;
        const float* modl = MOD + (size_t)l * 5 * 6144;
        const float* xc_in = args.in[0]; const float* xl_in = args.in[1];
        const float* xc_cur = out; const float* xl_cur = out + (size_t)4096 * 1024;
        pg8::StaticOrder S;
#ifdef DBG_DUP
        for (int rep = 0; rep < ((sp == DBG_DUP) ? 2 : 1); ++rep) {
        if (rep) xcd_barrier(xbar);
#endif
        switch (sp) {
        case 0: {
            const bool first = (l == 0); const int lane = FRESH_LANE();
            norm_mod_rows(first ? xc_in : xc_cur, first ? xl_in : xl_cur, PAR + P_N1G + l * 1024, modl, 0, 1024, Hb, gw, NGW, lane);
        } break;
        case 1: {
            pg8::Gemm g{Hb, (const bf16*)(ws + W_IN) + (size_t)l * NIN * DM, M_TOK, NIN, DM}; S.init(M_TOK, NIN, G, bx);
            EpiIn E{ws, out, l};

#ifndef CUT_IN
            pg8::gemm_phase<EpiIn, pg8::StaticOrder, true, true>(L, g, S, E, wave);
#endif

        } break;
        case 2: {
            SsmArgs SA{PAR + P_LAMR + l * 2048, PAR + P_LAMI + l * 2048, PAR + P_LSTEP + l * 32, PAR + P_BRE + (size_t)l * 32768, PAR + P_BIM + (size_t)l * 32768, PAR + P_CRE + (size_t)l * 32768, PAR + P_CIM + (size_t)l * 32768,
                       Ub, YF, YB, SSMF, PAR + P_SSM0, out + O_SSM, l};
            for (int item = bx; item < 768; item += G) {
                if (item < 256) {
                    const int b = item >> 6, h = (item >> 3) & 7, qb = item & 7, kvh = h >> 2;
                    const bf16* Qw = QA + ((size_t)4096 * 8 + (size_t)(b * 8 + h) * 2048 + qb * 256 + wave * 32) * 64;
                    const size_t co = ((size_t)((l * 4 + b) * 2 + kvh) * 256) * 64, lo = ((size_t)4096 * 2 + (size_t)(b * 2 + kvh) * 2048) * 64;
                    bf16* Ow = OA + ((size_t)4096 + b * 2048 + qb * 256 + wave * 32) * 512 + h * 64;

#ifndef CUT_ATT
                    att::attn_unit<false>(Qw, CKAK + co, CKAV + co, KA + lo, VA + lo, 36, Ow, 512, (char*)lds, 0, 0, nullptr, wave);
#endif

                } else if (item < 384) {
                    const int i = item - 256, b = i >> 5, h = (i >> 3) & 3, qb = i & 7, r0 = 4 * qb;
                    const int rlo = clampi(r0 - 4, 0, 24), rhi = clampi(r0 - 1, 0, 24) + 7, NT = 4 + rhi - rlo + 1;
                    const bf16* Qw = QC + ((size_t)4096 * 4 + (size_t)(b * 4 + h) * 2048 + qb * 256 + wave * 32) * 64;
                    const size_t co = ((size_t)((l * 4 + b) * 4 + h) * 256) * 64, lo = ((size_t)4096 * 4 + (size_t)(b * 4 + h) * 2048 + rlo * 64) * 64;
                    bf16* Ow = OC + ((size_t)4096 + b * 2048 + qb * 256 + wave * 32) * 256 + h * 64;

#ifndef CUT_NA
                    att::attn_unit<true>(Qw, CKCK + co, CKCV + co, KC + lo, VC + lo, NT, Ow, 256, (char*)lds, r0 + (wave >> 1), rlo, PAR + P_NAB + (size_t)(l * 4 + h) * 465, wave);
#endif

                } else if (item < 512) {
                    const int i = item - 384, b = i >> 3, h = i & 7, kvh = h >> 2;
                    const bf16* Qw = QA + ((size_t)(b * 8 + h) * 256 + wave * 32) * 64;
                    const size_t co = ((size_t)(b * 2 + kvh) * 256) * 64;
                    bf16* Ow = OA + ((size_t)b * 256 + wave * 32) * 512 + h * 64;

#ifndef CUT_ATT
 att::attn_unit<false>(Qw, KA + co, VA + co, KA, VA, 4, Ow, 512, (char*)lds, 0, 0, nullptr, wave);
#endif

                } else if (item < 576) {
                    const int i = item - 512, b = i >> 2, h = i & 3;
                    const bf16* Qw = QC + ((size_t)(b * 4 + h) * 256 + wave * 32) * 64;
                    const size_t co = ((size_t)(b * 4 + h) * 256) * 64;
                    bf16* Ow = OC + ((size_t)b * 256 + wave * 32) * 256 + h * 64;

#ifndef CUT_ATT
 att::attn_unit<false>(Qw, KC + co, VC + co, KC, VC, 4, Ow, 256, (char*)lds, 0, 0, nullptr, wave);
#endif

                } else {
                    const int wu = (item - 576) * 8 + wave;
                    LAS float* buf = (LAS float*)(L + wave * SSM_WAVE_BYTES);

#ifndef CUT_SSM
                    if (wu < 512) ssm_unit(SA, 0, wu >> 5, (wu >> 1) & 15, wu & 1, 0, buf);
                    else { const int w2 = wu - 512; ssm_unit(SA, 1, w2 >> 8, (w2 >> 4) & 15, (w2 >> 3) & 1, w2 & 7, buf); }
#endif
                    asm volatile("s_waitcnt vmcnt(0) lgkmcnt(0)" ::: "memory");
                    __syncthreads();
                }
            }
        } break;
        case 3: {
            SsmArgs SA{PAR + P_LAMR + l * 2048, PAR + P_LAMI + l * 2048, PAR + P_LSTEP + l * 32, PAR + P_BRE + (size_t)l * 32768, PAR + P_BIM + (size_t)l * 32768, PAR + P_CRE + (size_t)l * 32768, PAR + P_CIM + (size_t)l * 32768,
                       Ub, YF, YB, SSMF, PAR + P_SSM0, out + O_SSM, l};
            LAS float* buf = (LAS float*)(L + wave * SSM_WAVE_BYTES);

#ifndef CUT_SSM
            for (int wu = wave * G + bx; wu < 1024; wu += 8 * G) ssm_unit(SA, 2, wu >> 8, (wu >> 4) & 15, (wu >> 3) & 1, wu & 7, buf);
#endif
            asm volatile("s_waitcnt vmcnt(0) lgkmcnt(0)" ::: "memory");
            __syncthreads();
        } break;
        case 4: {
            pg8::StaticOrder SG; SG.init(M_TOK, 256, G, bx); Unit ug;
            if (SG.next(0, ug)) {
                const int tid = wave * 64 + FRESH_LANE();
                const float* dv = PAR + P_SSMD + l * 256;
                for (int i = 0; i < 32; ++i) { const int idx = tid + 512 * i, r = idx >> 6, c = (idx & 63) * 4; const size_t o = (size_t)(ug.pm * 256 + r) * 256 + c;
                    const f32x4 y = *(const f32x4*)(YF + o) + *(const f32x4*)(YB + o) + *(const f32x4*)(dv + c) * *(const f32x4*)(Ub + o); f32x4 q;
#pragma unroll
                    for (int j = 0; j < 4; ++j) { const float v = y[j]; q[j] = 0.5f * v * (1.0f + tanhf(0.7978845608028654f * (v + 0.044715f * v * v * v))); }
                    u32x2 w; w.x = cvtpk(q[0], q[1]); w.y = cvtpk(q[2], q[3]); *(u32x2*)(OB + o) = w; }
                __threadfence(); __syncthreads();
                pg8::Gemm g{OB, (const bf16*)(ws + W_GLU) + (size_t)l * 256 * 256, M_TOK, 256, 256};
                EpiGlu E{OB};
                pg8::gemm_phase<EpiGlu, pg8::StaticOrder, true, true>(L, g, SG, E, wave);
            }
        } break;
        case 5: {
            S.init(M_TOK, DM, G, bx);
            { pg8::Gemm g{OA, (const bf16*)(ws + W_BRA) + (size_t)l * DM * 512, M_TOK, DM, 512}; EpiBr<0> E{GATES, MF, nullptr}; pg8::gemm_phase<EpiBr<0>, pg8::StaticOrder, true, true>(L, g, S, E, wave); }
            { pg8::Gemm g{OC, (const bf16*)(ws + W_BRC) + (size_t)l * DM * 256, M_TOK, DM, 256}; EpiBr<1> E{GATES + 2048, MF, nullptr}; pg8::gemm_phase<EpiBr<1>, pg8::StaticOrder, true, true>(L, g, S, E, wave); }
            { pg8::Gemm g{OB, (const bf16*)(ws + W_BRB) + (size_t)l * DM * 256, M_TOK, DM, 256}; EpiBr<2> E{GATES + 1024, MF, Hb}; pg8::gemm_phase<EpiBr<2>, pg8::StaticOrder, true, true>(L, g, S, E, wave); }
        } break;
        case 6: {
            S.init(M_TOK, DM, G, bx);
            pg8::Gemm g{Hb, (const bf16*)(ws + W_OUT) + (size_t)l * DM * DM, M_TOK, DM, DM};
            EpiRes E{l == 0 ? xc_in : xc_cur, l == 0 ? xl_in : xl_cur, out, modl + 2048};
            pg8::gemm_phase<EpiRes, pg8::StaticOrder, true, true>(L, g, S, E, wave);
        } break;
        case 7: {
            const int lane = FRESH_LANE();
            norm_mod_rows(xc_cur, xl_cur, PAR + P_N2G + l * 1024, modl, 3072, 4096, Hb, gw, NGW, lane);
        } break;
        case 8: {
            pg8::Gemm g{Hb, (const bf16*)(ws + W_GU) + (size_t)l * NGU * DM, M_TOK, NGU, DM}; S.init(M_TOK, NGU, G, bx);
            EpiSwiglu E{ACT};
            pg8::gemm_phase<EpiSwiglu, pg8::StaticOrder, true, true>(L, g, S, E, wave);
        } break;
        case 9: {
            S.init(M_TOK, DM, G, bx);
            pg8::Gemm g{ACT, (const bf16*)(ws + W_FD) + (size_t)l * DM * DFF, M_TOK, DM, DFF};
            EpiRes E{xc_cur, xl_cur, out, modl + 5120};
            pg8::gemm_phase<EpiRes, pg8::StaticOrder, true, true>(L, g, S, E, wave);
        } break;
        }
#ifdef DBG_DUP
        }
#endif
    }
}

extern "C" void kernel_launch(void* const* d_in, const int* in_sizes, int n_in, void* d_out, int out_size, void* d_ws, size_t ws_size, hipStream_t stream) {
    static int grid = 0;
    if (grid == 0) {
        if (n_in != 33 || ws_size < WS_END) { fprintf(stderr, "kernel_launch: unexpected n_in %d / ws_size %zu\n", n_in, ws_size); grid = -1; return; }
        int dev = 0, cus = 0, per_cu = 0;
        hipGetDevice(&dev); hipDeviceGetAttribute(&cus, hipDeviceAttributeMultiprocessorCount, dev);
        if (hipFuncSetAttribute((const void*)mega_fwd, hipFuncAttributeMaxDynamicSharedMemorySize, LDS_BYTES) != hipSuccess) { fprintf(stderr, "kernel_launch: hipFuncSetAttribute failed\n"); grid = -1; return; }
        if (hipOccupancyMaxActiveBlocksPerMultiprocessor(&per_cu, (const void*)mega_fwd, 512, LDS_BYTES) != hipSuccess || per_cu < 1) { fprintf(stderr, "kernel_launch: occupancy query says %d\n", per_cu); per_cu = 1; }
        (void)hipGetLastError();
        grid = cus * 1;
        fprintf(stderr, "kernel_launch: cus %d per_cu %d grid %d ws %zu\n", cus, per_cu, grid, ws_size);
    }
    if (grid < 0) return;
    Args a{};
    for (int i = 0; i < 33; ++i) a.in[i] = (const float*)d_in[i];
    a.out = (float*)d_out; a.ws = (unsigned char*)d_ws;
#if MK_MULTI
    for (int ph = 0; ph < N_PHASES; ++ph) { a.ph_lo = ph; a.ph_hi = ph + 1; hipLaunchKernelGGL(mega_fwd, dim3(grid), dim3(512), LDS_BYTES, stream, a); }
#else
    a.ph_lo = 0; a.ph_hi = N_PHASES;
    void* kargs[] = {&a};
    hipError_t e = hipLaunchCooperativeKernel((const void*)mega_fwd, dim3(grid), dim3(512), kargs, LDS_BYTES, stream);
    if (e != hipSuccess) fprintf(stderr, "cooperative launch failed: %s (grid %d)\n", hipGetErrorString(e), grid);
#endif
}
```

Measured before the change: 1.725 ms.

## Restructure SSM scan, fuse GELU epilogue, add flag sync between GLU and branch GEMMs

Replaces the SSM unit with templated per-direction scans that run forward then backward in one wave. The backward pass fuses the combine, D-skip and GELU write to bf16, which removes the separate elementwise pass and the YB buffer. Chunk length drops to 128 and the next input chunk is prefetched. The GLU GEMM phase is merged into the branch-projection phase: per-row-tile flags, with spin waits, replace a grid barrier, and the MF accumulator becomes bf16. Trailing vmcnt waits are also dropped from the epilogues. The risks are spin-wait stalls, bf16 accumulation error and memory-ordering hazards.

```diff
diff --git a/kernel.hip b/kernel.hip
--- a/kernel.hip
+++ b/kernel.hip
@@ -173,7 +173,7 @@
 constexpr int M_TOK = 12288, M_CTX = 4096, DM = 1024, NIN = 4864, DFF = 2816, NGU = 5632;
 constexpr float EPS = 1e-6f, LOG2E = 1.4426950408889634f, C2 = 0.125f * 1.4426950408889634f;
 constexpr size_t MiB = 1u << 20;
-constexpr size_t WS_ROPE = 0, WS_QKG = 16384, WS_BAR = 32768, WS_MOD = 65536, WS_SSMF = 512 * 1024, WS_CKAK = 1 * MiB, WS_CKAV = 1 * MiB + 512 * 1024, WS_CKCK = 2 * MiB, WS_CKCV = 3 * MiB;
+constexpr size_t WS_ROPE = 0, WS_QKG = 16384, WS_BAR = 32768, WS_FLAG = 49152, WS_MOD = 65536, WS_SSMF = 512 * 1024, WS_CKAK = 1 * MiB, WS_CKAV = 1 * MiB + 512 * 1024, WS_CKCK = 2 * MiB, WS_CKCV = 3 * MiB;
 constexpr size_t WS_W = 4 * MiB;
 constexpr size_t W_IN = WS_W, W_BRA = W_IN + 2ull * NIN * DM * 2, W_BRB = W_BRA + 2ull * DM * 512 * 2, W_BRC = W_BRB + 2ull * DM * 256 * 2, W_OUT = W_BRC + 2ull * DM * 256 * 2,
                  W_GU = W_OUT + 2ull * DM * DM * 2, W_FD = W_GU + 2ull * NGU * DM * 2, W_GLU = W_FD + 2ull * DM * DFF * 2, W_END = W_GLU + 2ull * 256 * 256 * 2;
@@ -181,7 +181,7 @@
 constexpr size_t WS_QKVU = 89 * MiB;
 constexpr size_t WS_QA = WS_QKVU, WS_KA = WS_QA + 12 * MiB, WS_VA = WS_KA + 3 * MiB, WS_U = WS_VA + 3 * MiB, WS_QC = WS_U + 12 * MiB, WS_KC = WS_QC + 6 * MiB, WS_VC = WS_KC + 6 * MiB;
 constexpr size_t WS_GATES = 137 * MiB;
-constexpr size_t WS_OA = 209 * MiB, WS_OB = 221 * MiB, WS_OC = 227 * MiB, WS_PAR = 233 * MiB, WS_END = 235 * MiB;
+constexpr size_t WS_OA = 209 * MiB, WS_OB = 221 * MiB, WS_OC = 227 * MiB, WS_PAR = 233 * MiB, WS_SSMF2 = 235 * MiB, WS_END = 236 * MiB;
 constexpr int P_N1G = 0, P_N2G = 2048, P_FING = 4096, P_SSM0 = 5120, P_LAMR = 37888, P_LAMI = 41984, P_LSTEP = 46080, P_BRE = 46144, P_BIM = 111680, P_CRE = 177216, P_CIM = 242752, P_SSMD = 308288, P_NAB = 308800;
 static_assert(W_END <= WS_H, "weights fit");
 constexpr size_t O_YP = 0, O_YS = 4194304, O_GAK = 12582912, O_GAV = 13631488, O_NAK = 14680064, O_NAV = 16777216, O_SSM = 18874368;
@@ -397,7 +397,6 @@
                         for (int n = 0; n < 2; ++n) { const f32x4 x = v[bj][n] * sc; u32x2 w; w.x = cvtpk(x[0], x[1]); w.y = cvtpk(x[2], x[3]); *(u32x2*)(dp + 32 * bj + 16 * n) = w; }
                 }
         }
-        VM_WAIT0();
     }
 };
 
@@ -426,7 +425,6 @@
                     for (int n = 0; n < 2; ++n) { const int c = col0 + bj * 128 + n * 16; const f32x4 xv = *(const f32x4*)(xs + c); *(f32x4*)(xd + c) = xv + gv[bj][n] * acc[ai][bj][m][n]; }
                 asm volatile("" ::: "memory");
             }
-        VM_WAIT0();
     }
 };
 
@@ -448,7 +446,6 @@
                     u32x2 w; w.x = cvtpk(r[0], r[1]); w.y = cvtpk(r[2], r[3]); *(u32x2*)(ap + 16 * n) = w; }
                 asm volatile("" ::: "memory");
             }
-        VM_WAIT0();
     }
 };
 
@@ -471,13 +468,12 @@
                         u32x2 w; w.x = cvtpk(y0 * sigmoidf_(a[0]), y1 * sigmoidf_(a[1])); w.y = cvtpk(y2 * sigmoidf_(a[2]), y3 * sigmoidf_(a[3])); *(u32x2*)q = w; }
                 asm volatile("" ::: "memory");
             }
-        VM_WAIT0();
     }
 };
 
 template <int MODE> struct EpiBr {
     static constexpr bool PERM = false, AFTER_DRAIN = false;
-    const bf16* G; float* MF; bf16* MG;
+    const bf16* G; bf16* MF; bf16* MG;
     __device__ __forceinline__ void operator()(const f32x4 (&acc)[2][2][4][2], const Unit& u, int wr, int wc, int fr_, int fq_) const {
         const int ln_ = FRESH_LANE(), fr = ln_ & 15, fq = ln_ >> 4;
         const int col0 = u.pn * 256 + wc * 32 + 4 * fq;
@@ -491,16 +487,12 @@
 #pragma unroll
                     for (int n = 0; n < 2; ++n) { const int c = col0 + bj * 128 + n * 16; const u32x2 gv = *(const u32x2*)(G + (size_t)row * 3072 + c); const f32x4 a = acc[ai][bj][m][n];
                         f32x4 r = {bf2f(gv.x & 0xffffu) * a[0], bf2f(gv.x >> 16) * a[1], bf2f(gv.y & 0xffffu) * a[2], bf2f(gv.y >> 16) * a[3]};
-#ifdef DBG_ZERO_BR
-                        if (MODE == DBG_ZERO_BR) r = r * 0.0f;
-#endif
-                        float* mp = MF + (size_t)row * 1024 + c;
-                        if (MODE >= 1) r = r + *(const f32x4*)mp;
-                        if (MODE <= 1) *(f32x4*)mp = r;
-                        else { u32x2 w; w.x = cvtpk(r[0], r[1]); w.y = cvtpk(r[2], r[3]); *(u32x2*)(MG + (size_t)row * 1024 + c) = w; } }
+                        bf16* mp = MF + (size_t)row * 1024 + c;
+                        if (MODE >= 1) { const u32x2 mv = *(const u32x2*)mp; r[0] += bf2f(mv.x & 0xffffu); r[1] += bf2f(mv.x >> 16); r[2] += bf2f(mv.y & 0xffffu); r[3] += bf2f(mv.y >> 16); }
+                        u32x2 w; w.x = cvtpk(r[0], r[1]); w.y = cvtpk(r[2], r[3]);
+                        *(u32x2*)((MODE <= 1 ? mp : MG + (size_t)row * 1024 + c)) = w; }
                 asm volatile("" ::: "memory");
             }
-        VM_WAIT0();
     }
 };
 
@@ -637,19 +629,16 @@
 #undef WAIT_BAR0
 }
 
-struct SsmArgs { const float *lam_re, *lam_im, *log_step, *b_re, *b_im, *c_re, *c_im;
-                 const float* U; float* YF; float* YB; float* F; const float* h0; float* out_ssm; int layer; };
-constexpr int SSM_PITCH = 132, SSM_WAVE_BYTES = 32 * SSM_PITCH * 4;
-__device__ __forceinline__ void split8(const float* v, bf16x8& h, bf16x8& l) {
-    unsigned hw[4], lw[4];
-#pragma unroll
-    for (int i = 0; i < 4; ++i) { const unsigned w = cvtpk(v[2 * i], v[2 * i + 1]); hw[i] = w; const float r0 = v[2 * i] - bf2f(w & 0xffffu), r1 = v[2 * i + 1] - bf2f(w >> 16); lw[i] = cvtpk(r0, r1); }
-    h = __builtin_bit_cast(bf16x8, (u32x4){hw[0], hw[1], hw[2], hw[3]}); l = __builtin_bit_cast(bf16x8, (u32x4){lw[0], lw[1], lw[2], lw[3]});
-}
-__device__ __forceinline__ void ssm_unit(const SsmArgs& A, int mode, int b, int g, int d, int k, LAS float* buf) {
+struct SsmArgs { const float *lam_re, *lam_im, *log_step, *b_re, *b_im, *c_re, *c_im, *dskip;
+                 const float* U; float* YF; bf16* OB; float* F; const float* h0; float* out_ssm; int layer; };
+constexpr int SSM_PITCH = 132, SSM_WAVE_BYTES = 32 * SSM_PITCH * 4, LCH = 128, NLCH = 2048 / LCH;
+template <int KIND, bool SECOND>
+__device__ __forceinline__ void ssm_dir(const SsmArgs& A, int b, int g, int d, int k, LAS float* buf) {
     const int lane = FRESH_LANE();
     const int hi = lane >> 5, l31 = lane & 31, fr = lane & 15, fq = lane >> 4;
     const int gd = d * 16 + g;
+    constexpr int CH = KIND == 0 ? 256 : LCH, NSC = CH / 32, L = KIND == 0 ? 256 : 2048;
+    const int seqrow0 = KIND == 0 ? b * 256 : 4096 + b * 2048;
     const float step = expf(A.log_step[gd]);
     float ar[2], ai[2], cr[2], ci[2];
 #pragma unroll
@@ -665,66 +654,86 @@
             for (int h2 = 0; h2 < 2; ++h2) { const float re_ = hi ? r[2 * h2 + 1] : r[2 * h2], im_ = hi ? im[2 * h2 + 1] : im[2 * h2];
                 Bf[q][2 * c4 + h2] = cr[q] * re_ - ci[q] * im_; Bf[2 + q][2 * c4 + h2] = cr[q] * im_ + ci[q] * re_; } } }
     bf16x8 Cf[4];
-#pragma unroll
-    for (int ks = 0; ks < 4; ++ks) { const float* cp = (ks < 2 ? A.c_re : A.c_im) + ((size_t)gd * 16 + fr) * 64 + 32 * (ks & 1) + 8 * fq; const float sg = ks < 2 ? 1.0f : -1.0f;
-        const f32x4 c0 = *(const f32x4*)cp * sg, c1 = *(const f32x4*)(cp + 4) * sg;
-        Cf[ks] = __builtin_bit_cast(bf16x8, (u32x4){cvtpk(c0[0], c0[1]), cvtpk(c0[2], c0[3]), cvtpk(c1[0], c1[1]), cvtpk(c1[2], c1[3])}); }
+    if (KIND != 1) {
+#pragma unroll
+        for (int ks = 0; ks < 4; ++ks) { const float* cp = (ks < 2 ? A.c_re : A.c_im) + ((size_t)gd * 16 + fr) * 64 + 32 * (ks & 1) + 8 * fq; const float sg = ks < 2 ? 1.0f : -1.0f;
+            const f32x4 c0 = *(const f32x4*)cp * sg, c1 = *(const f32x4*)(cp + 4) * sg;
+            Cf[ks] = __builtin_bit_cast(bf16x8, (u32x4){cvtpk(c0[0], c0[1]), cvtpk(c0[2], c0[3]), cvtpk(c1[0], c1[1]), cvtpk(c1[2], c1[3])}); }
+    }
     const float sar = hi ? ar[1] : ar[0], sai = hi ? ai[1] : ai[0];
-    const int L = mode == 0 ? 256 : 2048; const int seqrow0 = mode == 0 ? b * 256 : 4096 + b * 2048;
     float hr = 0.f, hm = 0.f;
-    if (mode == 2) {
+    if (KIND == 2) {
         const size_t so = ((((size_t)(b * 2 + A.layer) * 2 + d) * 2) * 16 + g) * 64 + lane;
         hr = A.h0[so]; hm = A.h0[so + 16 * 64];
         float pr = sar, pi = sai;
 #pragma unroll
-        for (int i = 0; i < 8; ++i) { const float nr = pr * pr - pi * pi, ni = 2.0f * pr * pi; pr = nr; pi = ni; }
-        for (int kk = 0; kk < k; ++kk) { const size_t fo = ((((size_t)(b * 16 + g) * 2 + d) * 8 + kk) * 2) * 64 + lane; const float fr_ = A.F[fo], fi_ = A.F[fo + 64];
-            const float nr = pr * hr - pi * hm + fr_, ni = pr * hm + pi * hr + fi_; hr = nr; hm = ni; }
-    }
-    float* Y = A.YF + (size_t)d * ((size_t)M_TOK * 256);
-#ifdef DBG_SSM_F32
-    float dbre[16], dbim[16];
-    { const float ccr = hi ? cr[1] : cr[0], cci = hi ? ci[1] : ci[0]; const float* br = A.b_re + ((size_t)gd * 64 + lane) * 16; const float* bi = A.b_im + ((size_t)gd * 64 + lane) * 16;
-#pragma unroll
-      for (int c = 0; c < 16; ++c) { dbre[c] = ccr * br[c] - cci * bi[c]; dbim[c] = ccr * bi[c] + cci * br[c]; } }
-#endif
-    for (int sc = 0; sc < 8; ++sc) {
-        const int s0 = 256 * k + 32 * sc;
-#ifdef DBG_SSM_F32
-        for (int j = 0; j < 32; ++j) { const int s = s0 + j; const int t = d ? L - 1 - s : s; const float* up = A.U + (size_t)(seqrow0 + t) * 256 + g * 16; float a_r = 0.f, a_i = 0.f;
-#pragma unroll
-            for (int c = 0; c < 16; ++c) { const float uv = up[c]; a_r = fmaf(dbre[c], uv, a_r); a_i = fmaf(dbim[c], uv, a_i); }
-            buf[j * SSM_PITCH + lane] = a_r; buf[j * SSM_PITCH + 64 + lane] = a_i; }
-#else
-        { const int s = s0 + l31; const int t = d ? L - 1 - s : s;
-          const float* up = A.U + (size_t)(seqrow0 + t) * 256 + g * 16;
-          float ua[8];
-#pragma unroll
-          for (int c4 = 0; c4 < 4; ++c4) { const f32x4 x = *(const f32x4*)(up + 4 * c4); ua[2 * c4] = hi ? x[1] : x[0]; ua[2 * c4 + 1] = hi ? x[3] : x[2]; }
-#pragma unroll
-          for (int n = 0; n < 4; ++n) { f32x16 D = f32x16{};
-#pragma unroll
-              for (int kk = 0; kk < 8; ++kk) D = __builtin_amdgcn_mfma_f32_32x32x2f32(ua[kk], Bf[n][kk], D, 0, 0, 0);
-#pragma unroll
-              for (int r = 0; r < 16; ++r) buf[crow(r, hi) * SSM_PITCH + 32 * n + l31] = D[r]; } }
-#endif
-#pragma unroll
-        for (int j = 0; j < 32; ++j) { const float re = buf[j * SSM_PITCH + lane], im = buf[j * SSM_PITCH + 64 + lane];
-            const float nr = fmaf(sar, hr, fmaf(-sai, hm, re)), ni = fmaf(sar, hm, fmaf(sai, hr, im)); hr = nr; hm = ni;
-            if (mode != 1) { buf[j * SSM_PITCH + lane] = hr; buf[j * SSM_PITCH + 64 + lane] = hm; } }
-        if (mode != 1) {
+        for (int i = 0; i < 7; ++i) { const float nr = pr * pr - pi * pi, ni = 2.0f * pr * pi; pr = nr; pi = ni; }
+        static_assert(LCH == 128, "power");
+        const float* Fp = A.F + ((((size_t)(b * 16 + g) * 2 + d) * NLCH) * 2) * 64 + lane;
+        float fre[NLCH - 1], fim[NLCH - 1];
+#pragma unroll
+        for (int kk = 0; kk < NLCH - 1; ++kk) { fre[kk] = Fp[(size_t)kk * 128]; fim[kk] = Fp[(size_t)kk * 128 + 64]; }
+#pragma unroll
+        for (int kk = 0; kk < NLCH - 1; ++kk) if (kk < k) { const float nr = pr * hr - pi * hm + fre[kk], ni = pr * hm + pi * hr + fim[kk]; hr = nr; hm = ni; }
+    }
+    float dsk = 0.f; if (KIND != 1 && SECOND) dsk = A.dskip[g * 16 + fr];
+    f32x4 un[4];
+    { const int s = CH * k + l31; const int t = d ? L - 1 - s : s; const float* up = A.U + (size_t)(seqrow0 + t) * 256 + g * 16;
+#pragma unroll
+      for (int c4 = 0; c4 < 4; ++c4) un[c4] = *(const f32x4*)(up + 4 * c4); }
+    for (int sc = 0; sc < NSC; ++sc) {
+        const int s0 = CH * k + 32 * sc;
+        float ua[8];
+#pragma unroll
+        for (int c4 = 0; c4 < 4; ++c4) { ua[2 * c4] = hi ? un[c4][1] : un[c4][0]; ua[2 * c4 + 1] = hi ? un[c4][3] : un[c4][2]; }
+        if (sc + 1 < NSC) { const int s = s0 + 32 + l31; const int t = d ? L - 1 - s : s; const float* up = A.U + (size_t)(seqrow0 + t) * 256 + g * 16;
+#pragma unroll
+            for (int c4 = 0; c4 < 4; ++c4) un[c4] = *(const f32x4*)(up + 4 * c4); }
+#pragma unroll
+        for (int n = 0; n < 4; ++n) { f32x16 D = f32x16{};
+#pragma unroll
+            for (int kk = 0; kk < 8; ++kk) D = __builtin_amdgcn_mfma_f32_32x32x2f32(ua[kk], Bf[n][kk], D, 0, 0, 0);
+#pragma unroll
+            for (int r = 0; r < 16; ++r) buf[crow(r, hi) * SSM_PITCH + 32 * n + l31] = D[r]; }
+        { float sre[32], sim[32];
+#pragma unroll
+          for (int j = 0; j < 32; ++j) { sre[j] = buf[j * SSM_PITCH + lane]; sim[j] = buf[j * SSM_PITCH + 64 + lane]; }
+#pragma unroll
+          for (int j = 0; j < 32; ++j) { const float nr = fmaf(sar, hr, fmaf(-sai, hm, sre[j])), ni = fmaf(sar, hm, fmaf(sai, hr, sim[j])); hr = nr; hm = ni; sre[j] = hr; sim[j] = hm; }
+          if (KIND != 1) {
+#pragma unroll
+              for (int j = 0; j < 32; ++j) { buf[j * SSM_PITCH + lane] = sre[j]; buf[j * SSM_PITCH + 64 + lane] = sim[j]; } } }
+        if (KIND != 1) {
+            size_t oo[2][4]; float yv[2][4], uv[2][4];
+#pragma unroll
+            for (int rt = 0; rt < 2; ++rt)
+#pragma unroll
+                for (int r = 0; r < 4; ++r) { const int s = s0 + 16 * rt + 4 * fq + r; const int t = d ? L - 1 - s : s; oo[rt][r] = (size_t)(seqrow0 + t) * 256 + g * 16 + fr;
+                    if (SECOND) { yv[rt][r] = A.YF[oo[rt][r]]; uv[rt][r] = A.U[oo[rt][r]]; } }
+            f32x4 acc2[2];
 #pragma unroll
             for (int rt = 0; rt < 2; ++rt) { f32x4 acc = {0.f, 0.f, 0.f, 0.f};
 #pragma unroll
                 for (int ks = 0; ks < 4; ++ks) { const LAS float* hp = buf + (16 * rt + fr) * SSM_PITCH + 32 * ks + 8 * fq; const f32x4 h0 = *(const LAS f32x4*)hp, h1 = *(const LAS f32x4*)(hp + 4);
                     const bf16x8 ahh = __builtin_bit_cast(bf16x8, (u32x4){cvtpk(h0[0], h0[1]), cvtpk(h0[2], h0[3]), cvtpk(h1[0], h1[1]), cvtpk(h1[2], h1[3])});
                     acc = __builtin_amdgcn_mfma_f32_16x16x32_bf16(ahh, Cf[ks], acc, 0, 0, 0); }
-#pragma unroll
-                for (int r = 0; r < 4; ++r) { const int s = s0 + 16 * rt + 4 * fq + r; const int t = d ? L - 1 - s : s; Y[(size_t)(seqrow0 + t) * 256 + g * 16 + fr] = acc[r]; } }
+                acc2[rt] = acc; }
+#pragma unroll
+            for (int rt = 0; rt < 2; ++rt)
+#pragma unroll
+                for (int r = 0; r < 4; ++r) {
+                    if (!SECOND) A.YF[oo[rt][r]] = acc2[rt][r];
+                    else { const float v = acc2[rt][r] + yv[rt][r] + dsk * uv[rt][r]; const float q = 0.5f * v * (1.0f + tanhf(0.7978845608028654f * (v + 0.044715f * v * v * v)));
+                           A.OB[oo[rt][r]] = (bf16)(cvtpk(q, 0.f) & 0xffffu); } }
         }
     }
-    if (mode == 0) { const size_t so = ((((size_t)(b * 2 + A.layer) * 2 + d) * 2) * 16 + g) * 64 + lane; A.out_ssm[so] = hr * DBG_SSM; A.out_ssm[so + 16 * 64] = hm * DBG_SSM; }
-    if (mode == 1) { const size_t fo = ((((size_t)(b * 16 + g) * 2 + d) * 8 + k) * 2) * 64 + lane; A.F[fo] = hr; A.F[fo + 64] = hm; }
+    if (KIND == 0) { const size_t so = ((((size_t)(b * 2 + A.layer) * 2 + d) * 2) * 16 + g) * 64 + lane; A.out_ssm[so] = hr; A.out_ssm[so + 16 * 64] = hm; }
+    if (KIND == 1) { const size_t fo = ((((size_t)(b * 16 + g) * 2 + d) * NLCH + k) * 2) * 64 + lane; A.F[fo] = hr; A.F[fo + 64] = hm; }
+}
+template <int KIND> __device__ __forceinline__ void ssm_both(const SsmArgs& A, int b, int g, int c, LAS float* buf) {
+    ssm_dir<KIND, false>(A, b, g, 0, c, buf);
+    asm volatile("s_waitcnt vmcnt(0)" ::: "memory");
+    ssm_dir<KIND, true>(A, b, g, 1, (KIND == 0 ? 0 : NLCH - 1 - c), buf);
 }
 
 __device__ __forceinline__ void norm_mod_rows(const float* xc, const float* xl, const float* g, const float* mod, int sh_off, int sc_off, bf16* H, int gw, int NGW, int lane) {
@@ -765,7 +774,7 @@
 }
 __device__ __forceinline__ void transpose_item(const float* W, int K, int N, bf16* WT, int mode, LAS float* scr, int item, int lane) {
     const int nblk = N / 32, kb = item / nblk, nb = item % nblk, k0 = 64 * kb, n0 = 32 * nb;
-#pragma unroll 8
+#pragma unroll
     for (int i = 0; i < 32; ++i) { const int kk = 2 * i + (lane >> 5); scr[kk * 33 + (lane & 31)] = W[(size_t)(k0 + kk) * N + n0 + (lane & 31)]; }
     asm volatile("s_waitcnt lgkmcnt(0)" ::: "memory");
     const int c = lane & 7;
@@ -777,7 +786,7 @@
 }
 
 struct Args { const float* in[33]; float* out; unsigned char* ws; int ph_lo, ph_hi; };
-constexpr int N_PHASES = 22;
+constexpr int N_PHASES = 20;
 
 __global__ void __launch_bounds__(512, 2) mega_fwd(Args args) {
     extern __shared__ __attribute__((aligned(16))) unsigned char lds[];
@@ -786,12 +795,15 @@
     unsigned* barw = (unsigned*)(args.ws + WS_BAR);
     volatile LAS unsigned* bst = (volatile LAS unsigned*)((LAS unsigned char*)lds + LDS_BYTES - 64);
     if (threadIdx.x == 0) { bst[0] = 0u; bst[1] = 0u; }
-    if (blockIdx.x == 0) for (int i = threadIdx.x; i < XCD_BAR_WORDS; i += 512) barw[i] = 0u;
+    if (blockIdx.x == 0) { for (int i = threadIdx.x; i < XCD_BAR_WORDS; i += 512) barw[i] = 0u; if (threadIdx.x < 64) ((unsigned*)(args.ws + WS_FLAG))[threadIdx.x] = 0u; }
     __syncthreads();
     XcdBarrier xbar; xbar.bar = barw; xbar.x = 0; xbar.st = bst;
     const int wave0 = __builtin_amdgcn_readfirstlane(threadIdx.x >> 6);
 #ifdef DBG_XSYNC
     for (int i = 0; i < DBG_XSYNC; ++i) grid.sync();
+#endif
+#ifdef DBG_DUP
+    int dup_done = -1;
 #endif
     for (int ph = args.ph_lo; ph < args.ph_hi; ++ph) {
         if (ph > args.ph_lo) { if (ph == args.ph_lo + 1) { grid.sync(); xbar = xcd_barrier_post(barw, bst); } else xcd_barrier(xbar); }
@@ -799,15 +811,18 @@
     const int gw = bx * 8 + wave, NGW = G * 8;
     unsigned char* ws = args.ws; asm volatile("" : "+s"(ws)); float* out = args.out; asm volatile("" : "+s"(out));
     float* MOD = (float*)(ws + WS_MOD); float* ROPE = (float*)(ws + WS_ROPE);
-    bf16* Hb = (bf16*)(ws + WS_H); float* YF = (float*)(ws + WS_H); float* YB = YF + (size_t)M_TOK * 256;
+    bf16* Hb = (bf16*)(ws + WS_H); float* YF = (float*)(ws + WS_H);
     bf16 *QA = (bf16*)(ws + WS_QA), *KA = (bf16*)(ws + WS_KA), *VA = (bf16*)(ws + WS_VA), *QC = (bf16*)(ws + WS_QC), *KC = (bf16*)(ws + WS_KC), *VC = (bf16*)(ws + WS_VC);
-    float* Ub = (float*)(ws + WS_U); float* MF = (float*)(ws + WS_QKVU);
+    float* Ub = (float*)(ws + WS_U); bf16* MF = (bf16*)(ws + WS_QKVU);
     bf16* GATES = (bf16*)(ws + WS_GATES); bf16* ACT = (bf16*)(ws + WS_GATES);
     bf16 *OA = (bf16*)(ws + WS_OA), *OB = (bf16*)(ws + WS_OB), *OC = (bf16*)(ws + WS_OC);
     bf16 *CKAK = (bf16*)(ws + WS_CKAK), *CKAV = (bf16*)(ws + WS_CKAV), *CKCK = (bf16*)(ws + WS_CKCK), *CKCV = (bf16*)(ws + WS_CKCV);
-    float* SSMF = (float*)(ws + WS_SSMF);
+    float* SSMF = (float*)(ws + WS_SSMF2); unsigned* FLAGS = (unsigned*)(ws + WS_FLAG);
 
         if (ph == 0) {
+#ifdef DBG_DUP_P0
+            for (int rep0 = 0; rep0 < 2; ++rep0) {
+#endif
             const int lane = FRESH_LANE(), tid = wave * 64 + lane;
             LAS float* S = (LAS float*)(L + 69632);
             LAS float* red = (LAS float*)(L + 90112);
@@ -860,19 +875,18 @@
                 transpose_item(args.in[23] + (size_t)l * 256 * 256, 256, 256, (bf16*)(ws + W_GLU) + (size_t)l * 256 * 256, 0, scr, r, lane);
             }
             __syncthreads();
+#ifdef DBG_DUP_P0
+            }
+#endif
             continue;
         }
         const float* const PAR = (const float*)(ws + WS_PAR);
         if (ph == N_PHASES - 1) { const int lane = FRESH_LANE(); final_norm_rows(out, PAR + P_FING, gw, NGW, lane); continue; }
-        const int l = (ph - 1) / 10, sp = (ph - 1) % 10;
+        const int l = (ph - 1) / 9, sp = (ph - 1) % 9;
         const float* modl = MOD + (size_t)l * 5 * 6144;
         const float* xc_in = args.in[0]; const float* xl_in = args.in[1];
         const float* xc_cur = out; const float* xl_cur = out + (size_t)4096 * 1024;
         pg8::StaticOrder S;
-#ifdef DBG_DUP
-        for (int rep = 0; rep < ((sp == DBG_DUP) ? 2 : 1); ++rep) {
-        if (rep) xcd_barrier(xbar);
-#endif
         switch (sp) {
         case 0: {
             const bool first = (l == 0); const int lane = FRESH_LANE();
@@ -889,111 +903,87 @@
         } break;
         case 2: {
             SsmArgs SA{PAR + P_LAMR + l * 2048, PAR + P_LAMI + l * 2048, PAR + P_LSTEP + l * 32, PAR + P_BRE + (size_t)l * 32768, PAR + P_BIM + (size_t)l * 32768, PAR + P_CRE + (size_t)l * 32768, PAR + P_CIM + (size_t)l * 32768,
-                       Ub, YF, YB, SSMF, PAR + P_SSM0, out + O_SSM, l};
-            for (int item = bx; item < 768; item += G) {
+                       PAR + P_SSMD + l * 256, Ub, YF, OB, SSMF, PAR + P_SSM0, out + O_SSM, l};
+            for (int item = bx; item < 864; item += G) {
                 if (item < 256) {
                     const int b = item >> 6, h = (item >> 3) & 7, qb = item & 7, kvh = h >> 2;
                     const bf16* Qw = QA + ((size_t)4096 * 8 + (size_t)(b * 8 + h) * 2048 + qb * 256 + wave * 32) * 64;
                     const size_t co = ((size_t)((l * 4 + b) * 2 + kvh) * 256) * 64, lo = ((size_t)4096 * 2 + (size_t)(b * 2 + kvh) * 2048) * 64;
                     bf16* Ow = OA + ((size_t)4096 + b * 2048 + qb * 256 + wave * 32) * 512 + h * 64;
-
-#ifndef CUT_ATT
                     att::attn_unit<false>(Qw, CKAK + co, CKAV + co, KA + lo, VA + lo, 36, Ow, 512, (char*)lds, 0, 0, nullptr, wave);
-#endif
-
                 } else if (item < 384) {
                     const int i = item - 256, b = i >> 5, h = (i >> 3) & 3, qb = i & 7, r0 = 4 * qb;
                     const int rlo = clampi(r0 - 4, 0, 24), rhi = clampi(r0 - 1, 0, 24) + 7, NT = 4 + rhi - rlo + 1;
                     const bf16* Qw = QC + ((size_t)4096 * 4 + (size_t)(b * 4 + h) * 2048 + qb * 256 + wave * 32) * 64;
                     const size_t co = ((size_t)((l * 4 + b) * 4 + h) * 256) * 64, lo = ((size_t)4096 * 4 + (size_t)(b * 4 + h) * 2048 + rlo * 64) * 64;
                     bf16* Ow = OC + ((size_t)4096 + b * 2048 + qb * 256 + wave * 32) * 256 + h * 64;
-
-#ifndef CUT_NA
                     att::attn_unit<true>(Qw, CKCK + co, CKCV + co, KC + lo, VC + lo, NT, Ow, 256, (char*)lds, r0 + (wave >> 1), rlo, PAR + P_NAB + (size_t)(l * 4 + h) * 465, wave);
-#endif
-
-                } else if (item < 512) {
-                    const int i = item - 384, b = i >> 3, h = i & 7, kvh = h >> 2;
+                } else if (item < 416) {
+                    const int wu = (item - 384) * 8 + wave;
+                    ssm_both<0>(SA, wu >> 4, wu & 15, 0, (LAS float*)(L + wave * SSM_WAVE_BYTES));
+                    asm volatile("s_waitcnt vmcnt(0) lgkmcnt(0)" ::: "memory"); __syncthreads();
+                } else if (item < 672) {
+                    const int wu = (item - 416) * 8 + wave;
+                    ssm_dir<1, false>(SA, wu >> 9, (wu >> 5) & 15, (wu >> 4) & 1, wu & 15, (LAS float*)(L + wave * SSM_WAVE_BYTES));
+                    asm volatile("s_waitcnt vmcnt(0) lgkmcnt(0)" ::: "memory"); __syncthreads();
+                } else if (item < 800) {
+                    const int i = item - 672, b = i >> 3, h = i & 7, kvh = h >> 2;
                     const bf16* Qw = QA + ((size_t)(b * 8 + h) * 256 + wave * 32) * 64;
                     const size_t co = ((size_t)(b * 2 + kvh) * 256) * 64;
                     bf16* Ow = OA + ((size_t)b * 256 + wave * 32) * 512 + h * 64;
-
-#ifndef CUT_ATT
- att::attn_unit<false>(Qw, KA + co, VA + co, KA, VA, 4, Ow, 512, (char*)lds, 0, 0, nullptr, wave);
-#endif
-
-                } else if (item < 576) {
-                    const int i = item - 512, b = i >> 2, h = i & 3;
+                    att::attn_unit<false>(Qw, KA + co, VA + co, KA, VA, 4, Ow, 512, (char*)lds, 0, 0, nullptr, wave);
+                } else {
+                    const int i = item - 800, b = i >> 2, h = i & 3;
                     const bf16* Qw = QC + ((size_t)(b * 4 + h) * 256 + wave * 32) * 64;
                     const size_t co = ((size_t)(b * 4 + h) * 256) * 64;
                     bf16* Ow = OC + ((size_t)b * 256 + wave * 32) * 256 + h * 64;
-
-#ifndef CUT_ATT
- att::attn_unit<false>(Qw, KC + co, VC + co, KC, VC, 4, Ow, 256, (char*)lds, 0, 0, nullptr, wave);
-#endif
-
-                } else {
-                    const int wu = (item - 576) * 8 + wave;
-                    LAS float* buf = (LAS float*)(L + wave * SSM_WAVE_BYTES);
-
-#ifndef CUT_SSM
-                    if (wu < 512) ssm_unit(SA, 0, wu >> 5, (wu >> 1) & 15, wu & 1, 0, buf);
-                    else { const int w2 = wu - 512; ssm_unit(SA, 1, w2 >> 8, (w2 >> 4) & 15, (w2 >> 3) & 1, w2 & 7, buf); }
-#endif
-                    asm volatile("s_waitcnt vmcnt(0) lgkmcnt(0)" ::: "memory");
-                    __syncthreads();
+                    att::attn_unit<false>(Qw, KC + co, VC + co, KC, VC, 4, Ow, 256, (char*)lds, 0, 0, nullptr, wave);
                 }
             }
         } break;
         case 3: {
             SsmArgs SA{PAR + P_LAMR + l * 2048, PAR + P_LAMI + l * 2048, PAR + P_LSTEP + l * 32, PAR + P_BRE + (size_t)l * 32768, PAR + P_BIM + (size_t)l * 32768, PAR + P_CRE + (size_t)l * 32768, PAR + P_CIM + (size_t)l * 32768,
-                       Ub, YF, YB, SSMF, PAR + P_SSM0, out + O_SSM, l};
-            LAS float* buf = (LAS float*)(L + wave * SSM_WAVE_BYTES);
-
-#ifndef CUT_SSM
-            for (int wu = wave * G + bx; wu < 1024; wu += 8 * G) ssm_unit(SA, 2, wu >> 8, (wu >> 4) & 15, (wu >> 3) & 1, wu & 7, buf);
-#endif
+                       PAR + P_SSMD + l * 256, Ub, YF, OB, SSMF, PAR + P_SSM0, out + O_SSM, l};
+            for (int wu = wave * G + bx; wu < 1024; wu += 8 * G) ssm_both<2>(SA, wu >> 8, (wu >> 4) & 15, wu & 15, (LAS float*)(L + wave * SSM_WAVE_BYTES));
             asm volatile("s_waitcnt vmcnt(0) lgkmcnt(0)" ::: "memory");
             __syncthreads();
         } break;
         case 4: {
             pg8::StaticOrder SG; SG.init(M_TOK, 256, G, bx); Unit ug;
             if (SG.next(0, ug)) {
-                const int tid = wave * 64 + FRESH_LANE();
-                const float* dv = PAR + P_SSMD + l * 256;
-                for (int i = 0; i < 32; ++i) { const int idx = tid + 512 * i, r = idx >> 6, c = (idx & 63) * 4; const size_t o = (size_t)(ug.pm * 256 + r) * 256 + c;
-                    const f32x4 y = *(const f32x4*)(YF + o) + *(const f32x4*)(YB + o) + *(const f32x4*)(dv + c) * *(const f32x4*)(Ub + o); f32x4 q;
-#pragma unroll
-                    for (int j = 0; j < 4; ++j) { const float v = y[j]; q[j] = 0.5f * v * (1.0f + tanhf(0.7978845608028654f * (v + 0.044715f * v * v * v))); }
-                    u32x2 w; w.x = cvtpk(q[0], q[1]); w.y = cvtpk(q[2], q[3]); *(u32x2*)(OB + o) = w; }
-                __threadfence(); __syncthreads();
                 pg8::Gemm g{OB, (const bf16*)(ws + W_GLU) + (size_t)l * 256 * 256, M_TOK, 256, 256};
                 EpiGlu E{OB};
                 pg8::gemm_phase<EpiGlu, pg8::StaticOrder, true, true>(L, g, SG, E, wave);
-            }
-        } break;
-        case 5: {
+                asm volatile("s_waitcnt vmcnt(0)" ::: "memory");
+                __syncthreads();
+                if (wave == 0) { __builtin_amdgcn_fence(__ATOMIC_RELEASE, "agent"); asm volatile("s_waitcnt vmcnt(0)" ::: "memory");
+                    if (FRESH_LANE() == 0) __hip_atomic_store(FLAGS + ug.pm, (unsigned)(l + 1), __ATOMIC_RELAXED, __HIP_MEMORY_SCOPE_AGENT); }
+            }
             S.init(M_TOK, DM, G, bx);
             { pg8::Gemm g{OA, (const bf16*)(ws + W_BRA) + (size_t)l * DM * 512, M_TOK, DM, 512}; EpiBr<0> E{GATES, MF, nullptr}; pg8::gemm_phase<EpiBr<0>, pg8::StaticOrder, true, true>(L, g, S, E, wave); }
             { pg8::Gemm g{OC, (const bf16*)(ws + W_BRC) + (size_t)l * DM * 256, M_TOK, DM, 256}; EpiBr<1> E{GATES + 2048, MF, nullptr}; pg8::gemm_phase<EpiBr<1>, pg8::StaticOrder, true, true>(L, g, S, E, wave); }
+            { Unit ub; if (S.next(0, ub)) {
+                if (wave == 0) { unsigned sp_ = 0; while (__hip_atomic_load(FLAGS + ub.pm, __ATOMIC_RELAXED, __HIP_MEMORY_SCOPE_AGENT) < (unsigned)(l + 1)) { __builtin_amdgcn_s_sleep(2); if (++sp_ > (1u << 24)) break; }
+                    __builtin_amdgcn_fence(__ATOMIC_ACQUIRE, "agent"); asm volatile("s_waitcnt vmcnt(0)" ::: "memory"); }
+                __syncthreads(); } }
             { pg8::Gemm g{OB, (const bf16*)(ws + W_BRB) + (size_t)l * DM * 256, M_TOK, DM, 256}; EpiBr<2> E{GATES + 1024, MF, Hb}; pg8::gemm_phase<EpiBr<2>, pg8::StaticOrder, true, true>(L, g, S, E, wave); }
         } break;
-        case 6: {
+        case 5: {
             S.init(M_TOK, DM, G, bx);
             pg8::Gemm g{Hb, (const bf16*)(ws + W_OUT) + (size_t)l * DM * DM, M_TOK, DM, DM};
             EpiRes E{l == 0 ? xc_in : xc_cur, l == 0 ? xl_in : xl_cur, out, modl + 2048};
             pg8::gemm_phase<EpiRes, pg8::StaticOrder, true, true>(L, g, S, E, wave);
         } break;
-        case 7: {
+        case 6: {
             const int lane = FRESH_LANE();
             norm_mod_rows(xc_cur, xl_cur, PAR + P_N2G + l * 1024, modl, 3072, 4096, Hb, gw, NGW, lane);
         } break;
-        case 8: {
+        case 7: {
             pg8::Gemm g{Hb, (const bf16*)(ws + W_GU) + (size_t)l * NGU * DM, M_TOK, NGU, DM}; S.init(M_TOK, NGU, G, bx);
             EpiSwiglu E{ACT};
             pg8::gemm_phase<EpiSwiglu, pg8::StaticOrder, true, true>(L, g, S, E, wave);
         } break;
-        case 9: {
+        case 8: {
             S.init(M_TOK, DM, G, bx);
             pg8::Gemm g{ACT, (const bf16*)(ws + W_FD) + (size_t)l * DM * DFF, M_TOK, DM, DFF};
             EpiRes E{xc_cur, xl_cur, out, modl + 5120};
@@ -1001,7 +991,7 @@
         } break;
         }
 #ifdef DBG_DUP
-        }
+        if (sp == DBG_DUP && dup_done != ph) { dup_done = ph; --ph; }
 #endif
     }
 }
```

After: 1.713 ms. About the same (-0.7%).
